# Optimization experiments

Hardware: AMD Instinct MI355X
Metric: run time of the kernel (lower is better)

Reference implementation:

```python
"""Hybrid streaming-encoder residual block: parallel token mixers with sigmoid-gated merge.

One trunk layer, repeated DEPTH times. All token mixers are chunk-causal (CHUNK = 64).
Each layer:
  adaLN modulation from the per-sequence conditioning vector c gives shift/scale/gate
  for the token-mixing sub-layer and the channel-mixing sub-layer.
  Token-mixing sub-layer on u = x*(1+scale)+shift:
    one combined input projection, columns partitioned into
      mixer A (LFM2-style short gated conv): B, C, h  -> y_A = B * causal_dwconv3(C * h)
      mixer B (DSA sparse attention): q, k, v (GQA, NoPE) + lightning indexer q_idx, k_idx, w_idx;
               each query keeps top-k keys by the indexer score among chunk-causal keys and
               attends over the gathered keys only
      branch gates g_A, g_B (per channel, from u)
    merged = sigmoid(g_A) * (y_A W_A) + sigmoid(g_B) * (y_B W_B); out = merged W_o
    x <- LayerNorm(alpha * x + (1 + gate) * out)             (DeepNorm post-norm)
  Channel-mixing sub-layer (ConvFFN gated MLP):
    [a, b] = u W_up; a = causal_dwconv3(a); y = (gelu(a) * b) W_down
    x <- LayerNorm(alpha * x + (1 + gate) * y)
Inputs: x (BATCH, SEQ, D_MODEL), c (BATCH, D_MODEL), per-layer weights stacked on a leading DEPTH axis.
Output: (BATCH, SEQ, D_MODEL).
"""
import jax, jax.numpy as jnp
from jax import lax
import numpy as np

D_MODEL = 2048
BATCH = 2
SEQ = 4096
DEPTH = 1

CHUNK = 64
CONV_W = 3
D_CONV = D_MODEL
N_HEADS = 16
N_KV_HEADS = 4
HEAD_DIM = 128
GROUP = N_HEADS // N_KV_HEADS
D_ATTN = N_HEADS * HEAD_DIM
D_KV = N_KV_HEADS * HEAD_DIM
IDX_HEADS = 16
IDX_DIM = 64
IDX_W_SCALE = (IDX_HEADS * IDX_DIM) ** -0.5
TOPK_MAX = 256
Q_BLOCK = 128
D_FF = 5632
ALPHA = (2.0 * DEPTH) ** 0.25
BETA = (8.0 * DEPTH) ** -0.25
LN_EPS = 1e-5
N_MOD = 6

_IN_SIZES = (D_CONV, D_CONV, D_CONV,
             D_ATTN, D_KV, D_KV,
             IDX_HEADS * IDX_DIM, IDX_DIM, IDX_HEADS,
             D_MODEL, D_MODEL)
D_IN = sum(_IN_SIZES)


def layer_norm(x, g, b):
    xf = x.astype(jnp.float32)
    mu = jnp.mean(xf, axis=-1, keepdims=True)
    var = jnp.mean(jnp.square(xf - mu), axis=-1, keepdims=True)
    y = (xf - mu) * lax.rsqrt(var + LN_EPS)
    return (y * g.astype(jnp.float32) + b.astype(jnp.float32)).astype(x.dtype)


def causal_dwconv(h, w):
    S = h.shape[1]
    hp = jnp.pad(h, ((0, 0), (CONV_W - 1, 0), (0, 0)))
    out = hp[:, 0:S] * w[0]
    for j in range(1, CONV_W):
        out = out + hp[:, j:j + S] * w[j]
    return out


def dsa_attention(q, k, v, q_idx, k_idx, w_idx):
    B, S = q.shape[0], q.shape[1]
    topk = min(TOPK_MAX, S // 4)
    nblk = S // Q_BLOCK
    key_pos = jnp.arange(S)
    f32 = jnp.float32
    k_idx32 = k_idx.astype(f32)

    def to_blocks(a):
        return jnp.swapaxes(a.reshape((B, nblk, Q_BLOCK) + a.shape[2:]), 0, 1)

    def block_fn(args):
        blk, qb, qib, wb = args
        q_pos = blk * Q_BLOCK + jnp.arange(Q_BLOCK)
        limit = (q_pos // CHUNK + 1) * CHUNK
        admissible = key_pos[None, :] < limit[:, None]
        dots = jnp.einsum('bqhd,bsd->bqhs', qib.astype(f32), k_idx32)
        score = jnp.einsum('bqh,bqhs->bqs', wb.astype(f32), jax.nn.relu(dots))
        score = jnp.where(admissible[None], score, -jnp.inf)
        _, sel = lax.top_k(score, topk)
        valid = sel < limit[None, :, None]
        ks = jax.vmap(lambda kb, ib: kb[ib])(k, sel)
        vs = jax.vmap(lambda vb, ib: vb[ib])(v, sel)
        qg = qb.reshape(B, Q_BLOCK, N_KV_HEADS, GROUP, HEAD_DIM)
        logits = jnp.einsum('bqngd,bqknd->bqngk', qg.astype(f32), ks.astype(f32)) * (HEAD_DIM ** -0.5)
        logits = jnp.where(valid[:, :, None, None, :], logits, -jnp.inf)
        p = jax.nn.softmax(logits, axis=-1)
        o = jnp.einsum('bqngk,bqknd->bqngd', p, vs.astype(f32))
        return o.reshape(B, Q_BLOCK, D_ATTN).astype(q.dtype)

    out = lax.map(block_fn, (jnp.arange(nblk), to_blocks(q), to_blocks(q_idx), to_blocks(w_idx)))
    return jnp.swapaxes(out, 0, 1).reshape(B, S, D_ATTN)


def setup_inputs(seed: int = 0) -> dict:
    key = jax.random.key(seed)
    ks = jax.random.split(key, 20)
    f32 = jnp.float32
    L = DEPTH

    def nrm(k, shape, scale):
        return jax.random.normal(k, shape, f32) * scale

    return {
        "x": nrm(ks[0], (BATCH, SEQ, D_MODEL), 1.0),
        "c": nrm(ks[1], (BATCH, D_MODEL), 1.0),
        "w_cond": nrm(ks[2], (L, D_MODEL, N_MOD * D_MODEL), 0.2 * D_MODEL ** -0.5),
        "b_cond": nrm(ks[3], (L, N_MOD * D_MODEL), 0.01),
        "w_in": nrm(ks[4], (L, D_MODEL, D_IN), D_MODEL ** -0.5),
        "conv_a": nrm(ks[5], (L, CONV_W, D_CONV), CONV_W ** -0.5),
        "idx_kn_g": 1.0 + nrm(ks[6], (L, IDX_DIM), 0.02),
        "idx_kn_b": nrm(ks[7], (L, IDX_DIM), 0.02),
        "w_a": nrm(ks[8], (L, D_CONV, D_MODEL), D_CONV ** -0.5),
        "w_b": nrm(ks[9], (L, D_ATTN, D_MODEL), D_ATTN ** -0.5),
        "w_o": nrm(ks[10], (L, D_MODEL, D_MODEL), BETA * D_MODEL ** -0.5),
        "ln1_g": 1.0 + nrm(ks[11], (L, D_MODEL), 0.02),
        "ln1_b": nrm(ks[12], (L, D_MODEL), 0.02),
        "w_up": nrm(ks[13], (L, D_MODEL, 2 * D_FF), D_MODEL ** -0.5),
        "conv_f": nrm(ks[14], (L, CONV_W, D_FF), CONV_W ** -0.5),
        "w_down": nrm(ks[15], (L, D_FF, D_MODEL), BETA * D_FF ** -0.5),
        "ln2_g": 1.0 + nrm(ks[16], (L, D_MODEL), 0.02),
        "ln2_b": nrm(ks[17], (L, D_MODEL), 0.02),
    }


def reference(x, c, w_cond, b_cond, w_in, conv_a, idx_kn_g, idx_kn_b, w_a, w_b, w_o,
              ln1_g, ln1_b, w_up, conv_f, w_down, ln2_g, ln2_b):
    B, S, D = x.shape
    offsets = [int(o) for o in np.cumsum(_IN_SIZES)[:-1]]
    c_act = jax.nn.silu(c)
    for l in range(DEPTH):
        mod = (jnp.einsum('bd,de->be', c_act, w_cond[l]) + b_cond[l])[:, None, :]
        sh_m, sc_m, g_m, sh_f, sc_f, g_f = jnp.split(mod, N_MOD, axis=-1)

        u = x * (1.0 + sc_m) + sh_m
        proj = jnp.einsum('bsd,de->bse', u, w_in[l])
        cb, cc, ch, q, k, v, qi, ki, wi, ga, gb = jnp.split(proj, offsets, axis=-1)

        y_a = cb * causal_dwconv(cc * ch, conv_a[l])

        ki = layer_norm(ki, idx_kn_g[l], idx_kn_b[l])
        y_b = dsa_attention(q.reshape(B, S, N_HEADS, HEAD_DIM),
                            k.reshape(B, S, N_KV_HEADS, HEAD_DIM),
                            v.reshape(B, S, N_KV_HEADS, HEAD_DIM),
                            qi.reshape(B, S, IDX_HEADS, IDX_DIM),
                            ki,
                            wi * IDX_W_SCALE)

        merged = (jax.nn.sigmoid(ga) * jnp.einsum('bsc,cd->bsd', y_a, w_a[l])
                  + jax.nn.sigmoid(gb) * jnp.einsum('bsc,cd->bsd', y_b, w_b[l]))
        mix_out = jnp.einsum('bsd,de->bse', merged, w_o[l])
        x = layer_norm(ALPHA * x + (1.0 + g_m) * mix_out, ln1_g[l], ln1_b[l])

        u = x * (1.0 + sc_f) + sh_f
        h_act, h_gate = jnp.split(jnp.einsum('bsd,df->bsf', u, w_up[l]), 2, axis=-1)
        h_act = causal_dwconv(h_act, conv_f[l])
        y = jnp.einsum('bsf,fd->bsd', jax.nn.gelu(h_act) * h_gate, w_down[l])
        x = layer_norm(ALPHA * x + (1.0 + g_f) * y, ln2_g[l], ln2_b[l])
    return x
```

## Files before the change

kernel.hip:

```cpp
#include <hip/hip_runtime.h>
#include <hip/hip_cooperative_groups.h>
#include <cstdio>
namespace cg = cooperative_groups;

#define LAS __attribute__((address_space(3)))
typedef unsigned short bf16_t;
typedef short bf16x8 __attribute__((ext_vector_type(8)));
typedef float f32x4 __attribute__((ext_vector_type(4)));
typedef float f32x16 __attribute__((ext_vector_type(16)));
typedef unsigned u32x4 __attribute__((ext_vector_type(4)));
typedef unsigned u32x2 __attribute__((ext_vector_type(2)));

#ifndef REP_P0
#define REP_P0 1
#endif
#ifndef REP_P1
#define REP_P1 1
#endif
#ifndef REP_P4
#define REP_P4 1
#endif
#ifndef REP_P5
#define REP_P5 1
#endif
constexpr int NB = 2, SEQ = 4096, DM = 2048, MT = NB * SEQ;
constexpr int NPROJ = 14592;
constexpr int DFF = 5632, NMOD = 12288;
constexpr float ALPHA = 1.189207115002721f;
constexpr float LN_EPS = 1e-5f;
constexpr int NWAVES = 8, NTHR = 512;
constexpr int LDS_BYTES = 147456;

constexpr size_t al256(size_t x) { return (x + 255) & ~(size_t)255; }
constexpr size_t WS_PART = 1u << 20;
constexpr size_t WS_MOD  = WS_PART + al256((size_t)8 * 2 * NMOD * 4);
constexpr size_t WS_WIN  = WS_MOD + al256((size_t)2 * NMOD * 4);
constexpr size_t WS_WA   = WS_WIN + (size_t)NPROJ * DM * 2;
constexpr size_t WS_WB   = WS_WA + (size_t)DM * DM * 2;
constexpr size_t WS_WO   = WS_WB + (size_t)DM * DM * 2;
constexpr size_t WS_WUP  = WS_WO + (size_t)DM * DM * 2;
constexpr size_t WS_WD   = WS_WUP + (size_t)2 * DFF * DM * 2;
constexpr size_t WS_U    = WS_WD + (size_t)DM * DFF * 2;
constexpr size_t ACT     = (size_t)MT * DM * 2;
constexpr size_t WS_CB   = WS_U + ACT;
constexpr size_t WS_CC   = WS_CB + ACT;
constexpr size_t WS_CH   = WS_CC + ACT;
constexpr size_t WS_Q    = WS_CH + ACT;
constexpr size_t WS_GA   = WS_Q + ACT;
constexpr size_t WS_GB   = WS_GA + ACT;
constexpr size_t WS_K    = WS_GB + ACT;
constexpr size_t WS_V    = WS_K + (size_t)MT * 512 * 2;
constexpr size_t WS_VT   = WS_V + (size_t)MT * 512 * 2;
constexpr size_t WS_QI   = WS_VT + (size_t)MT * 512 * 2;
constexpr size_t WS_KW   = WS_QI + (size_t)MT * 1024 * 2;
constexpr size_t WS_KIB  = WS_KW + (size_t)MT * 256 * 2;
constexpr size_t WS_WIF  = WS_KIB + (size_t)MT * 64 * 2;
constexpr size_t WS_MASK = WS_WIF + (size_t)MT * 16 * 4;
constexpr size_t WS_END  = WS_MASK + (size_t)MT * 64 * 8;
constexpr size_t WS_Z    = WS_CC;
constexpr size_t WS_HA   = WS_CB;
constexpr size_t WS_HG   = WS_CB + (size_t)MT * DFF * 2;
constexpr size_t WS_Z2   = WS_CB;
static_assert(WS_HG + (size_t)MT * DFF * 2 <= WS_K, "up-proj overlay fits in the proj region");

__device__ __forceinline__ unsigned cvt_pk_bf16(float lo, float hi) { unsigned r; asm volatile("v_cvt_pk_bf16_f32 %0, %1, %2" : "=v"(r) : "v"(lo), "v"(hi)); return r; }
__device__ __forceinline__ float bflo(unsigned w) { return __uint_as_float(w << 16); }
__device__ __forceinline__ float bfhi(unsigned w) { return __uint_as_float(w & 0xffff0000u); }
__device__ __forceinline__ float sigmoidf_(float g) { return __builtin_amdgcn_rcpf(1.0f + __expf(-g)); }
__device__ __forceinline__ float wave_sum(float v) {
#pragma unroll
    for (int o = 1; o < 64; o <<= 1) v += __shfl_xor(v, o);
    return v;
}

namespace pg8 {
constexpr int BM = 256, BK = 64, HALF = 128, HTB = HALF * BK * 2, STAGE_BYTES = 8 * HTB, NXCD = 8, WGM = 8;
__host__ __device__ __forceinline__ int lds_byte(int r, int c) { const int st = (r >> 4) * 2 + (c >> 5), rr = r & 15, cc = c & 31, ob = rr * 64 + cc * 2; return st * 1024 + (ob ^ (((ob >> 9) & 1) << 5)); }
__host__ __device__ __forceinline__ void stage_rc(int b, int& R, int& C) { const int st = b / 1024, sb = b % 1024, swz = sb ^ (((sb >> 9) & 1) << 5); R = (st >> 1) * 16 + swz / 64; C = (st & 1) * 32 + (swz % 64) / 2; }
__host__ __device__ __forceinline__ int perm32(int rho) { const int n = rho >> 4, i = rho & 15; return 8 * (i >> 2) + 4 * n + (i & 3); }
struct Unit { int pm, pn; };
struct Gemm { const bf16_t* A; const bf16_t* Bt; int M, N, K; };
struct StaticOrder {
    int nM, nN, nwg, G, c;
    __host__ __device__ void init(int M, int N, int G_, int c_) { nM = M / BM; nN = N / BM; nwg = nM * nN; G = G_; c = c_; }
    __host__ __device__ bool next(int i, Unit& u) const {
        const long L = (long)i * G + c; if (L >= nwg) return false;
        int wgid = (int)L; { const int q = nwg / NXCD, r = nwg % NXCD, xcd = wgid % NXCD, off = wgid / NXCD; wgid = (xcd < r ? xcd * (q + 1) : r * (q + 1) + (xcd - r) * q) + off; }
        const int nig = WGM * nN, gid = wgid / nig, fm = gid * WGM, gsz = (nM - fm) < WGM ? (nM - fm) : WGM;
        u.pm = fm + ((wgid % nig) % gsz); u.pn = (wgid % nig) / gsz; return true;
    }
};
template <class Epi>
__device__ __forceinline__ void gemm_phase(LAS unsigned char* lds, const Gemm g, const StaticOrder& S, const Epi& E) {
    const int tid = threadIdx.x, wid = __builtin_amdgcn_readfirstlane(tid >> 6), lane = tid & 63, wr = wid >> 2, wc = wid & 3, fr = lane & 15, fq = lane >> 4;
    const int K = g.K, nt = K / BK;
    unsigned voffA[2], voffB[2];
#pragma unroll
    for (int i = 0; i < 2; ++i) { int R, C; stage_rc(tid * 16 + i * 8192, R, C); const int Rb = (R & ~31) + perm32(R & 31);
        voffA[i] = (unsigned)(R * K + C) * 2u; voffB[i] = (unsigned)(Rb * K + C) * 2u; }
    const size_t kstep = (size_t)(BK * 2);
    const size_t hstep = (size_t)HALF * K * 2;
    const size_t tstep = 2 * hstep;
    const unsigned ldsw = (unsigned)wid * 1024u;
    const int aoff = lds_byte(wr * 64 + fr, fq * 8), boff = lds_byte(wc * 32 + fr, fq * 8);
#define PG8_SA(b, h) (((b) * 2 + (h)) * HTB)
#define PG8_SB(b, h) ((4 + (b) * 2 + (h)) * HTB)
#define PG8_STAGE(bufoff, gbase, voff) do { _Pragma("unroll") for (int _i = 0; _i < 2; ++_i) \
        __builtin_amdgcn_global_load_lds((const unsigned*)((const char*)(gbase) + (voff)[_i]), (LAS unsigned*)(lds + (bufoff) + ldsw + _i * 8192), 16, 0, 0); } while (0)
#define PG8_LDA(dst, b, h) do { _Pragma("unroll") for (int m = 0; m < 4; ++m) _Pragma("unroll") for (int k = 0; k < 2; ++k) dst[m][k] = *(const LAS bf16x8*)(lds + PG8_SA(b, h) + aoff + m * 2048 + k * 1024); } while (0)
#define PG8_LDB(dst, b, h) do { _Pragma("unroll") for (int n = 0; n < 2; ++n) _Pragma("unroll") for (int k = 0; k < 2; ++k) dst[n][k] = *(const LAS bf16x8*)(lds + PG8_SB(b, h) + boff + n * 2048 + k * 1024); } while (0)
#define PG8_MMA(ai, bj, At, Bt) do { __builtin_amdgcn_s_setprio(1); _Pragma("unroll") for (int m = 0; m < 4; ++m) _Pragma("unroll") for (int n = 0; n < 2; ++n) _Pragma("unroll") for (int k = 0; k < 2; ++k) \
        acc[ai][bj][m][n] = __builtin_amdgcn_mfma_f32_16x16x32_bf16(Bt[n][k], At[m][k], acc[ai][bj][m][n], 0, 0, 0); __builtin_amdgcn_s_setprio(0); } while (0)
#define PG8_WAIT_V(n) asm volatile("s_waitcnt vmcnt(" #n ")" ::: "memory")
#define PG8_WAIT_L(n) asm volatile("s_waitcnt lgkmcnt(" #n ")" ::: "memory")
#define PG8_BAR __builtin_amdgcn_s_barrier()
#define PG8_SCHED __builtin_amdgcn_sched_barrier(0)
    Unit cur, nxt; int ui = 0;
    if (!S.next(0, cur)) return;
    f32x4 acc[2][2][4][2];
#pragma unroll
    for (int a = 0; a < 2; ++a)
#pragma unroll
        for (int b = 0; b < 2; ++b)
#pragma unroll
            for (int m = 0; m < 4; ++m)
#pragma unroll
                for (int n = 0; n < 2; ++n) acc[a][b][m][n] = (f32x4){0.f, 0.f, 0.f, 0.f};
    bf16x8 At[4][2], B0[2][2], B1[2][2];
    const char* cA = (const char*)g.A + (size_t)cur.pm * tstep; const char* cB = (const char*)g.Bt + (size_t)cur.pn * tstep;
    PG8_STAGE(PG8_SB(0, 0), cB, voffB); PG8_STAGE(PG8_SA(0, 0), cA, voffA); PG8_STAGE(PG8_SB(0, 1), cB + hstep, voffB); PG8_STAGE(PG8_SA(0, 1), cA + hstep, voffA);
    if (wr == 1) PG8_BAR;
    PG8_WAIT_V(4); PG8_BAR;
    PG8_STAGE(PG8_SB(1, 0), cB + kstep, voffB); PG8_STAGE(PG8_SA(1, 0), cA + kstep, voffA); PG8_STAGE(PG8_SB(1, 1), cB + hstep + kstep, voffB);
    PG8_WAIT_V(6); PG8_BAR;
    for (;;) {
        const bool has_next = S.next(ui + 1, nxt);
        const char* nA = has_next ? (const char*)g.A + (size_t)nxt.pm * tstep : cA; const char* nB = has_next ? (const char*)g.Bt + (size_t)nxt.pn * tstep : cB;
        for (int t = 0; t < nt; t += 2) {
            const bool last = (t == nt - 2);
            const char* a1 = cA + (size_t)(t + 1) * kstep;
            const char* a2 = last ? nA : cA + (size_t)(t + 2) * kstep; const char* b2 = last ? nB : cB + (size_t)(t + 2) * kstep;
            const char* a3 = a2 + kstep; const char* b3 = b2 + kstep;
            PG8_LDB(B0, 0, 0); PG8_SCHED; PG8_LDA(At, 0, 0); PG8_STAGE(PG8_SA(1, 1), a1 + hstep, voffA);
            PG8_WAIT_L(8); PG8_BAR; PG8_WAIT_L(0); PG8_MMA(0, 0, At, B0); PG8_BAR; PG8_SCHED;
            PG8_LDB(B1, 0, 1); PG8_STAGE(PG8_SB(0, 0), b2, voffB);
            PG8_BAR; PG8_WAIT_L(0); PG8_MMA(0, 1, At, B1); PG8_BAR;
            PG8_LDA(At, 0, 1); PG8_STAGE(PG8_SA(0, 0), a2, voffA);
            PG8_BAR; PG8_WAIT_L(0); PG8_MMA(1, 0, At, B0); PG8_BAR; PG8_SCHED;
            PG8_STAGE(PG8_SB(0, 1), b2 + hstep, voffB);
            PG8_WAIT_V(6); PG8_BAR; PG8_MMA(1, 1, At, B1); PG8_BAR;
            PG8_LDB(B0, 1, 0); PG8_SCHED; PG8_LDA(At, 1, 0); PG8_STAGE(PG8_SA(0, 1), a2 + hstep, voffA);
            PG8_WAIT_L(8); PG8_BAR; PG8_WAIT_L(0); PG8_MMA(0, 0, At, B0); PG8_BAR; PG8_SCHED;
            PG8_LDB(B1, 1, 1); PG8_STAGE(PG8_SB(1, 0), b3, voffB);
            PG8_BAR; PG8_WAIT_L(0); PG8_MMA(0, 1, At, B1); PG8_BAR;
            PG8_LDA(At, 1, 1); PG8_STAGE(PG8_SA(1, 0), a3, voffA);
            PG8_BAR; PG8_WAIT_L(0); PG8_MMA(1, 0, At, B0); PG8_BAR; PG8_SCHED;
            PG8_STAGE(PG8_SB(1, 1), b3 + hstep, voffB);
            PG8_WAIT_V(6); PG8_BAR; PG8_MMA(1, 1, At, B1); PG8_BAR;
        }
        E(acc, cur, wr, wc, fr, fq);
        if (!has_next) break;
#pragma unroll
        for (int a = 0; a < 2; ++a)
#pragma unroll
            for (int b = 0; b < 2; ++b)
#pragma unroll
                for (int m = 0; m < 4; ++m)
#pragma unroll
                    for (int n = 0; n < 2; ++n) acc[a][b][m][n] = (f32x4){0.f, 0.f, 0.f, 0.f};
        cur = nxt; cA = nA; cB = nB; ++ui;
    }
    PG8_WAIT_V(0);
    if (wr == 0) PG8_BAR;
    PG8_BAR;
#undef PG8_SA
#undef PG8_SB
#undef PG8_STAGE
#undef PG8_LDA
#undef PG8_LDB
#undef PG8_MMA
#undef PG8_WAIT_V
#undef PG8_WAIT_L
#undef PG8_BAR
#undef PG8_SCHED
}
}

typedef f32x4 AccT[2][2][4][2];
#define EPI_LOOP_BEGIN \
    _Pragma("unroll") for (int ai = 0; ai < 2; ++ai) _Pragma("unroll") for (int m = 0; m < 4; ++m) { \
        const int row = u.pm * 256 + ai * 128 + wr * 64 + m * 16 + fr; \
        _Pragma("unroll") for (int bj = 0; bj < 2; ++bj) { const int ct = bj * 128 + wc * 32 + 8 * fq;   \
            const f32x4 v0 = acc[ai][bj][m][0], v1 = acc[ai][bj][m][1];
#define EPI_LOOP_END } }

struct EpiProj {
    unsigned char* ws;
    __device__ __forceinline__ void operator()(const AccT& acc, const pg8::Unit& u, int wr, int wc, int fr, int fq) const {
        const int pn = u.pn; bf16_t* base; int ld, c0;
        if (pn < 8)       { base = (bf16_t*)(ws + WS_CB); ld = 2048; c0 = pn * 256; }
        else if (pn < 16) { base = (bf16_t*)(ws + WS_CC); ld = 2048; c0 = (pn - 8) * 256; }
        else if (pn < 24) { base = (bf16_t*)(ws + WS_CH); ld = 2048; c0 = (pn - 16) * 256; }
        else if (pn < 32) { base = (bf16_t*)(ws + WS_Q);  ld = 2048; c0 = (pn - 24) * 256; }
        else if (pn < 34) { base = (bf16_t*)(ws + WS_K);  ld = 512;  c0 = (pn - 32) * 256; }
        else if (pn < 36) { base = (bf16_t*)(ws + WS_V);  ld = 512;  c0 = (pn - 34) * 256; }
        else if (pn < 40) { base = (bf16_t*)(ws + WS_QI); ld = 1024; c0 = (pn - 36) * 256; }
        else if (pn < 48) { base = (bf16_t*)(ws + WS_GA); ld = 2048; c0 = (pn - 40) * 256; }
        else if (pn < 56) { base = (bf16_t*)(ws + WS_GB); ld = 2048; c0 = (pn - 48) * 256; }
        else              { base = (bf16_t*)(ws + WS_KW); ld = 256;  c0 = 0; }
        EPI_LOOP_BEGIN
            u32x4 w; w.x = cvt_pk_bf16(v0[0], v0[1]); w.y = cvt_pk_bf16(v0[2], v0[3]); w.z = cvt_pk_bf16(v1[0], v1[1]); w.w = cvt_pk_bf16(v1[2], v1[3]);
            *(u32x4*)(base + (size_t)row * ld + c0 + ct) = w;
        EPI_LOOP_END
    }
};
struct EpiUp {
    bf16_t* HA; bf16_t* HG;
    __device__ __forceinline__ void operator()(const AccT& acc, const pg8::Unit& u, int wr, int wc, int fr, int fq) const {
        bf16_t* base = (u.pn < 22) ? HA : HG; const int c0 = (u.pn < 22 ? u.pn : u.pn - 22) * 256;
        EPI_LOOP_BEGIN
            u32x4 w; w.x = cvt_pk_bf16(v0[0], v0[1]); w.y = cvt_pk_bf16(v0[2], v0[3]); w.z = cvt_pk_bf16(v1[0], v1[1]); w.w = cvt_pk_bf16(v1[2], v1[3]);
            *(u32x4*)(base + (size_t)row * DFF + c0 + ct) = w;
        EPI_LOOP_END
    }
};
struct EpiGate1 {
    const bf16_t* G; float* TMP;
    __device__ __forceinline__ void operator()(const AccT& acc, const pg8::Unit& u, int wr, int wc, int fr, int fq) const {
        EPI_LOOP_BEGIN
            const size_t off = (size_t)row * DM + u.pn * 256 + ct;
            const u32x4 g = *(const u32x4*)(G + off);
            f32x4 o0, o1;
            o0[0] = sigmoidf_(bflo(g.x)) * v0[0]; o0[1] = sigmoidf_(bfhi(g.x)) * v0[1]; o0[2] = sigmoidf_(bflo(g.y)) * v0[2]; o0[3] = sigmoidf_(bfhi(g.y)) * v0[3];
            o1[0] = sigmoidf_(bflo(g.z)) * v1[0]; o1[1] = sigmoidf_(bfhi(g.z)) * v1[1]; o1[2] = sigmoidf_(bflo(g.w)) * v1[2]; o1[3] = sigmoidf_(bfhi(g.w)) * v1[3];
            *(f32x4*)(TMP + off) = o0; *(f32x4*)(TMP + off + 4) = o1;
        EPI_LOOP_END
    }
};
struct EpiGate2 {
    const bf16_t* G; const float* TMP; bf16_t* OUT;
    __device__ __forceinline__ void operator()(const AccT& acc, const pg8::Unit& u, int wr, int wc, int fr, int fq) const {
        EPI_LOOP_BEGIN
            const size_t off = (size_t)row * DM + u.pn * 256 + ct;
            const u32x4 g = *(const u32x4*)(G + off);
            const f32x4 t0 = *(const f32x4*)(TMP + off), t1 = *(const f32x4*)(TMP + off + 4);
            f32x4 o0, o1;
            o0[0] = t0[0] + sigmoidf_(bflo(g.x)) * v0[0]; o0[1] = t0[1] + sigmoidf_(bfhi(g.x)) * v0[1]; o0[2] = t0[2] + sigmoidf_(bflo(g.y)) * v0[2]; o0[3] = t0[3] + sigmoidf_(bfhi(g.y)) * v0[3];
            o1[0] = t1[0] + sigmoidf_(bflo(g.z)) * v1[0]; o1[1] = t1[1] + sigmoidf_(bfhi(g.z)) * v1[1]; o1[2] = t1[2] + sigmoidf_(bflo(g.w)) * v1[2]; o1[3] = t1[3] + sigmoidf_(bfhi(g.w)) * v1[3];
            u32x4 w; w.x = cvt_pk_bf16(o0[0], o0[1]); w.y = cvt_pk_bf16(o0[2], o0[3]); w.z = cvt_pk_bf16(o1[0], o1[1]); w.w = cvt_pk_bf16(o1[2], o1[3]);
            *(u32x4*)(OUT + off) = w;
        EPI_LOOP_END
    }
};
struct EpiRes {
    const float* X; const float* gmod  ; float* Z;
    __device__ __forceinline__ void operator()(const AccT& acc, const pg8::Unit& u, int wr, int wc, int fr, int fq) const {
        const float* gm = gmod + (u.pm >= 16 ? NMOD : 0) + u.pn * 256;
        EPI_LOOP_BEGIN
            const size_t off = (size_t)row * DM + u.pn * 256 + ct;
            const f32x4 x0 = *(const f32x4*)(X + off), x1 = *(const f32x4*)(X + off + 4);
            const f32x4 g0 = *(const f32x4*)(gm + ct), g1 = *(const f32x4*)(gm + ct + 4);
            f32x4 o0, o1;
#pragma unroll
            for (int j = 0; j < 4; ++j) { o0[j] = ALPHA * x0[j] + (1.0f + g0[j]) * v0[j]; o1[j] = ALPHA * x1[j] + (1.0f + g1[j]) * v1[j]; }
            *(f32x4*)(Z + off) = o0; *(f32x4*)(Z + off + 4) = o1;
        EPI_LOOP_END
    }
};

template <bool WIN>
__device__ __forceinline__ void transpose_item(const float* W, int K, int N, int NP, bf16_t* WT, LAS unsigned* scr, int item, int lane) {
    const int nblk = NP / 64, kb = item / nblk, nb = item % nblk, k0 = 64 * kb, n0 = 64 * nb;
    const int cl = lane & 15, kr = lane >> 4;
    const int np = n0 + 4 * cl; int sc = np; bool valid = true;
    if (WIN) {
        if (np < 10240) sc = np;
        else if (np < 12288) sc = 10320 + (np - 10240);
        else if (np < 14336) sc = 12368 + (np - 12288);
        else if (np < 14416) sc = 10240 + (np - 14336);
        else { valid = false; sc = 0; }
    }
    const float* src = W + (size_t)(k0 + 2 * kr) * N + sc;
    f32x4 va[8], vb[8];
#pragma unroll
    for (int i = 0; i < 8; ++i) {
        va[i] = *(const f32x4*)(src + (size_t)(8 * i) * N); vb[i] = *(const f32x4*)(src + (size_t)(8 * i + 1) * N);
        if (WIN && !valid) { va[i] = (f32x4){0.f, 0.f, 0.f, 0.f}; vb[i] = va[i]; } }
#pragma unroll
    for (int i = 0; i < 8; ++i)
#pragma unroll
        for (int j = 0; j < 4; ++j) scr[(4 * i + kr) * 65 + 4 * cl + j] = cvt_pk_bf16(va[i][j], vb[i][j]);
    asm volatile("s_waitcnt lgkmcnt(0)" ::: "memory");
    const int c = lane & 7;
#pragma unroll
    for (int j = 0; j < 8; ++j) { const int n = (lane >> 3) + 8 * j; const LAS unsigned* s = scr + (4 * c) * 65 + n;
        u32x4 o; o.x = s[0]; o.y = s[65]; o.z = s[130]; o.w = s[195];
        *(u32x4*)(WT + (size_t)(n0 + n) * K + k0 + 8 * c) = o; }
    asm volatile("s_waitcnt lgkmcnt(0)" ::: "memory");
}
__device__ __forceinline__ void transpose_rest(const float* w_a, const float* w_b, const float* w_o, const float* w_up, const float* w_down,
                                               bf16_t* WA_T, bf16_t* WB_T, bf16_t* WO_T, bf16_t* WUP_T, bf16_t* WD_T, LAS unsigned* scr, int w, int nw, int lane) {
    constexpr int I_SQ = 32 * 32, I_UP = 32 * 176, I_DN = 88 * 32;
    for (int it = w; it < 3 * I_SQ + I_UP + I_DN; it += nw) {
        int r = it;
        if (r < I_SQ) { transpose_item<false>(w_a, DM, DM, DM, WA_T, scr, r, lane); continue; } r -= I_SQ;
        if (r < I_SQ) { transpose_item<false>(w_b, DM, DM, DM, WB_T, scr, r, lane); continue; } r -= I_SQ;
        if (r < I_SQ) { transpose_item<false>(w_o, DM, DM, DM, WO_T, scr, r, lane); continue; } r -= I_SQ;
        if (r < I_UP) { transpose_item<false>(w_up, DM, 2 * DFF, 2 * DFF, WUP_T, scr, r, lane); continue; } r -= I_UP;
        transpose_item<false>(w_down, DFF, DM, DM, WD_T, scr, r, lane);
    }
}

#define XB_TMO      128
#define XB_XCNT(j)  (256  + 64 * (j))
#define XB_XSUB(j)  (1280 + 64 * (j))
#define XB_XGEN(j)  (2304 + 64 * (j))
#define XB_TOP      3328
#define XB_TOPGEN   3392
#define XCD_BAR_WORDS 3456
#define XB_SPIN_CAP (1u << 20)
__device__ __forceinline__ unsigned xb_ld(unsigned* p)              { return __hip_atomic_load(p, __ATOMIC_RELAXED, __HIP_MEMORY_SCOPE_AGENT); }
__device__ __forceinline__ unsigned xb_add(unsigned* p, unsigned v) { return __hip_atomic_fetch_add(p, v, __ATOMIC_RELAXED, __HIP_MEMORY_SCOPE_AGENT); }
__device__ __forceinline__ unsigned xb_xcc_id() { return (unsigned)__builtin_amdgcn_s_getreg((3 << 11) | 20) & 0xFu; }
#define XB_SPIN(cond, bar) do { unsigned _sp = 0; while (cond) { __builtin_amdgcn_s_sleep(1); \
    if ((++_sp & 255u) == 0u) { if (xb_ld(&(bar)[XB_TMO])) break; if (_sp > XB_SPIN_CAP) { atomicAdd(&(bar)[XB_TMO], 1u); break; } } } } while (0)
struct XcdBarrier { unsigned* bar; unsigned x; volatile LAS unsigned* st; };
__device__ __forceinline__ XcdBarrier xcd_barrier_post(unsigned* bar, volatile LAS unsigned* st) {
    XcdBarrier b; b.bar = bar; b.x = xb_xcc_id(); b.st = st;
    if (threadIdx.x == 0) (void)xb_add(&bar[XB_XCNT(b.x)], 1u);
    return b;
}
__device__ __forceinline__ void xcd_barrier_complete(unsigned* bar, unsigned x, unsigned& nloc, unsigned& nx) {
    const unsigned G = gridDim.x * gridDim.y * gridDim.z;
    unsigned sum, cnt, mine, sp = 0u;
    for (;;) {
        sum = 0u; cnt = 0u; mine = 0u;
#pragma unroll
        for (unsigned j = 0; j < 16; ++j) { const unsigned c = xb_ld(&bar[XB_XCNT(j)]); sum += c; cnt += (c > 0u) ? 1u : 0u; mine = (j == x) ? c : mine; }
        if (sum == G) break;
        __builtin_amdgcn_s_sleep(1);
        if ((++sp & 255u) == 0u) { if (xb_ld(&bar[XB_TMO])) break; if (sp > XB_SPIN_CAP) { atomicAdd(&bar[XB_TMO], 1u); break; } }
    }
    nloc = mine > 0u ? mine : 1u; nx = cnt > 0u ? cnt : 1u;
}
__device__ __forceinline__ void xcd_barrier(const XcdBarrier& b) {
    asm volatile("s_waitcnt vmcnt(0)" ::: "memory");
    __syncthreads();
    if (threadIdx.x == 0) {
        unsigned* bar = b.bar;
        __builtin_amdgcn_s_waitcnt(0);
        unsigned nloc = b.st[0], nx = b.st[1];
        if (nloc == 0u) { xcd_barrier_complete(bar, b.x, nloc, nx); b.st[0] = nloc; b.st[1] = nx; }
        const unsigned old = xb_add(&bar[XB_XSUB(b.x)], 1u);
        const unsigned gen = old / nloc;
        if (old + 1u == (gen + 1u) * nloc) {
            __builtin_amdgcn_fence(__ATOMIC_RELEASE, "agent");
            asm volatile("s_waitcnt vmcnt(0)" ::: "memory");
            const unsigned og = xb_add(&bar[XB_TOP], 1u);
            const unsigned tg = og / nx;
            if (og + 1u == (tg + 1u) * nx) xb_add(&bar[XB_TOPGEN], 1u);
            else XB_SPIN(xb_ld(&bar[XB_TOPGEN]) == tg, bar);
            __builtin_amdgcn_fence(__ATOMIC_ACQUIRE, "agent");
            xb_add(&bar[XB_XGEN(b.x)], 1u);
            asm volatile("s_waitcnt vmcnt(0)" ::: "memory");
        } else {
            XB_SPIN(xb_ld(&bar[XB_XGEN(b.x)]) == gen, bar);
            __builtin_amdgcn_fence(__ATOMIC_ACQUIRE, "agent");
            asm volatile("s_waitcnt vmcnt(0)" ::: "memory");
        }
    }
    __syncthreads();
}

struct Args { const float* in[18]; float* out; unsigned char* ws; };

__global__ void __launch_bounds__(NTHR, 2) fwd_megakernel(Args args) {
    extern __shared__ __attribute__((aligned(16))) unsigned char lds_raw[];
    LAS unsigned char* lds = (LAS unsigned char*)lds_raw;
    cg::grid_group grid = cg::this_grid();
    const int tid = threadIdx.x, lane = tid & 63, wave = __builtin_amdgcn_readfirstlane(tid >> 6);
    const int G = gridDim.x, bx = blockIdx.x;
    const int vcu = (G % 8 == 0) ? (bx % 8) * (G / 8) + bx / 8 : bx;
    const int gw = vcu * NWAVES + wave, NGW = G * NWAVES;
    const int gtid = vcu * NTHR + tid, NGT = G * NTHR;

    const float* x = args.in[0]; const float* cvec = args.in[1]; const float* w_cond = args.in[2]; const float* b_cond = args.in[3];
    const float* w_in = args.in[4]; const float* conv_a = args.in[5]; const float* kn_g = args.in[6]; const float* kn_b = args.in[7];
    const float* w_a = args.in[8]; const float* w_b = args.in[9]; const float* w_o = args.in[10]; const float* ln1_g = args.in[11]; const float* ln1_b = args.in[12];
    const float* w_up = args.in[13]; const float* conv_f = args.in[14]; const float* w_down = args.in[15]; const float* ln2_g = args.in[16]; const float* ln2_b = args.in[17];
    float* out = args.out; unsigned char* ws = args.ws;
    float* PART = (float*)(ws + WS_PART); float* MOD = (float*)(ws + WS_MOD);
    bf16_t* WIN_T = (bf16_t*)(ws + WS_WIN); bf16_t* WA_T = (bf16_t*)(ws + WS_WA); bf16_t* WB_T = (bf16_t*)(ws + WS_WB); bf16_t* WO_T = (bf16_t*)(ws + WS_WO);
    bf16_t* WUP_T = (bf16_t*)(ws + WS_WUP); bf16_t* WD_T = (bf16_t*)(ws + WS_WD);
    bf16_t* U = (bf16_t*)(ws + WS_U);
    bf16_t* CB = (bf16_t*)(ws + WS_CB); bf16_t* CC = (bf16_t*)(ws + WS_CC); bf16_t* CH = (bf16_t*)(ws + WS_CH); bf16_t* Q = (bf16_t*)(ws + WS_Q);
    bf16_t* GA = (bf16_t*)(ws + WS_GA); bf16_t* GB = (bf16_t*)(ws + WS_GB); bf16_t* KB = (bf16_t*)(ws + WS_K); bf16_t* VB = (bf16_t*)(ws + WS_V);
    bf16_t* VT = (bf16_t*)(ws + WS_VT); bf16_t* QI = (bf16_t*)(ws + WS_QI); bf16_t* KW = (bf16_t*)(ws + WS_KW); bf16_t* KIB = (bf16_t*)(ws + WS_KIB);
    float* WIF = (float*)(ws + WS_WIF); unsigned long long* MASK = (unsigned long long*)(ws + WS_MASK);
    float* Z = (float*)(ws + WS_Z); float* Z2 = (float*)(ws + WS_Z2); bf16_t* HA = (bf16_t*)(ws + WS_HA); bf16_t* HG = (bf16_t*)(ws + WS_HG);
    float* X1 = out; float* TMP = out;
    unsigned* BARW = (unsigned*)ws;
    volatile LAS unsigned* bst = (volatile LAS unsigned*)(lds + 131072);
    if (tid < 2) bst[tid] = 0u;
    if (bx == 0) for (int i = tid; i < XCD_BAR_WORDS; i += NTHR) __hip_atomic_store(BARW + i, 0u, __ATOMIC_RELAXED, __HIP_MEMORY_SCOPE_AGENT);

    for (int rep_ = 0; rep_ < REP_P0; ++rep_) {
    {
        LAS float* cact = (LAS float*)lds;
        for (int i = tid; i < 2 * DM; i += NTHR) { const float c = cvec[i]; cact[i] = c / (1.0f + __expf(-c)); }
        __syncthreads();
        for (int item = gw; item < 8 * 192; item += NGW) {
            const int kc = item / 192, cb = item % 192, col = cb * 64 + (lane & 15) * 4, kq = lane >> 4;
            f32x4 a0 = {0.f, 0.f, 0.f, 0.f}, a1 = {0.f, 0.f, 0.f, 0.f};
            const float* wp = w_cond + (size_t)(kc * 256 + kq) * NMOD + col;
#pragma unroll 8
            for (int i = 0; i < 64; ++i) { const f32x4 w = *(const f32x4*)(wp + (size_t)(4 * i) * NMOD); const int k = kc * 256 + kq + 4 * i;
                const float s0 = cact[k], s1 = cact[DM + k]; a0 += s0 * w; a1 += s1 * w; }
#pragma unroll
            for (int j = 0; j < 4; ++j) { a0[j] += __shfl_xor(a0[j], 16); a0[j] += __shfl_xor(a0[j], 32); a1[j] += __shfl_xor(a1[j], 16); a1[j] += __shfl_xor(a1[j], 32); }
            if (lane < 16) { *(f32x4*)(PART + (size_t)(kc * 2 + 0) * NMOD + col) = a0; *(f32x4*)(PART + (size_t)(kc * 2 + 1) * NMOD + col) = a1; }
        }
        LAS unsigned* scr = (LAS unsigned*)(lds + 16384 + wave * 8448);
        for (int it = gw; it < 32 * (NPROJ / 64); it += NGW) transpose_item<true>(w_in, DM, 14416, NPROJ, WIN_T, scr, it, lane);
    }
    __syncthreads();
    }
    grid.sync();
    const XcdBarrier xbar = xcd_barrier_post(BARW, bst);

    for (int rep_ = 0; rep_ < REP_P1; ++rep_) {
    {
        for (int idx = gtid; idx < 2 * NMOD; idx += NGT) { const int b = idx / NMOD, e = idx % NMOD; float s = b_cond[e];
#pragma unroll
            for (int kc = 0; kc < 8; ++kc) s += PART[(size_t)(kc * 2 + b) * NMOD + e];
            MOD[idx] = s; }
        for (int rb = vcu; rb < MT / 32; rb += G) {
            const int b = rb >> 7, col = (tid & 255) * 8, r0 = rb * 32 + (tid >> 8) * 16;
            f32x4 sh0 = *(const f32x4*)(b_cond + col), sh1 = *(const f32x4*)(b_cond + col + 4), sc0 = *(const f32x4*)(b_cond + DM + col), sc1 = *(const f32x4*)(b_cond + DM + col + 4);
#pragma unroll
            for (int kc = 0; kc < 8; ++kc) { const float* p = PART + (size_t)(kc * 2 + b) * NMOD + col;
                sh0 += *(const f32x4*)(p); sh1 += *(const f32x4*)(p + 4); sc0 += *(const f32x4*)(p + DM); sc1 += *(const f32x4*)(p + DM + 4); }
#pragma unroll 4
            for (int r = 0; r < 16; ++r) { const size_t off = (size_t)(r0 + r) * DM + col;
                const f32x4 x0 = *(const f32x4*)(x + off), x1 = *(const f32x4*)(x + off + 4);
                f32x4 u0, u1;
#pragma unroll
                for (int j = 0; j < 4; ++j) { u0[j] = x0[j] * (1.0f + sc0[j]) + sh0[j]; u1[j] = x1[j] * (1.0f + sc1[j]) + sh1[j]; }
                u32x4 w; w.x = cvt_pk_bf16(u0[0], u0[1]); w.y = cvt_pk_bf16(u0[2], u0[3]); w.z = cvt_pk_bf16(u1[0], u1[1]); w.w = cvt_pk_bf16(u1[2], u1[3]);
                *(u32x4*)(U + off) = w; }
        }
    }
    xcd_barrier(xbar);
    }

    {
        pg8::Gemm g{U, WIN_T, MT, NPROJ, DM}; pg8::StaticOrder S; S.init(MT, NPROJ, G, bx);
        { pg8::Unit tu; const int nfull = (MT / 256) * (NPROJ / 256) - 7 * G;
          if (nfull > 0 && nfull < G && !S.next(7, tu)) { LAS unsigned* scr = (LAS unsigned*)(lds + wave * 8448);
              transpose_rest(w_a, w_b, w_o, w_up, w_down, WA_T, WB_T, WO_T, WUP_T, WD_T, scr, (bx - nfull) * NWAVES + wave, (G - nfull) * NWAVES, lane); }
          else if (!(nfull > 0 && nfull < G)) { LAS unsigned* scr = (LAS unsigned*)(lds + wave * 8448);
              transpose_rest(w_a, w_b, w_o, w_up, w_down, WA_T, WB_T, WO_T, WUP_T, WD_T, scr, gw, NGW, lane); } }
        __syncthreads();
        EpiProj E{ws};
        pg8::gemm_phase<EpiProj>(lds, g, S, E);
    }
    xcd_barrier(xbar);

    {
        for (int un = gtid; un < (MT / 16) * 256; un += NGT) {
            const int cg8 = un & 255, rb = un >> 8, col = cg8 * 8, m0 = rb * 16, t0 = m0 & (SEQ - 1);
            float w0[8], w1[8], w2[8], p1[8], p2[8];
#pragma unroll
            for (int j = 0; j < 8; ++j) { w0[j] = conv_a[col + j]; w1[j] = conv_a[DM + col + j]; w2[j] = conv_a[2 * DM + col + j]; p1[j] = 0.f; p2[j] = 0.f; }
            if (t0 != 0) {
                const u32x4 c2 = *(const u32x4*)(CC + (size_t)(m0 - 2) * DM + col), h2 = *(const u32x4*)(CH + (size_t)(m0 - 2) * DM + col);
                const u32x4 c1 = *(const u32x4*)(CC + (size_t)(m0 - 1) * DM + col), h1 = *(const u32x4*)(CH + (size_t)(m0 - 1) * DM + col);
#pragma unroll
                for (int j = 0; j < 4; ++j) { p2[2 * j] = bflo(c2[j]) * bflo(h2[j]); p2[2 * j + 1] = bfhi(c2[j]) * bfhi(h2[j]); p1[2 * j] = bflo(c1[j]) * bflo(h1[j]); p1[2 * j + 1] = bfhi(c1[j]) * bfhi(h1[j]); }
            }
#pragma unroll 4
            for (int r = 0; r < 16; ++r) { const size_t off = (size_t)(m0 + r) * DM + col;
                const u32x4 cc = *(const u32x4*)(CC + off), ch = *(const u32x4*)(CH + off), cb = *(const u32x4*)(CB + off);
                float p0[8], y[8];
#pragma unroll
                for (int j = 0; j < 4; ++j) { p0[2 * j] = bflo(cc[j]) * bflo(ch[j]); p0[2 * j + 1] = bfhi(cc[j]) * bfhi(ch[j]); }
#pragma unroll
                for (int j = 0; j < 8; ++j) { const float cv = w0[j] * p2[j] + w1[j] * p1[j] + w2[j] * p0[j]; const float cbv = (j & 1) ? bfhi(cb[j >> 1]) : bflo(cb[j >> 1]); y[j] = cbv * cv; p2[j] = p1[j]; p1[j] = p0[j]; }
                u32x4 w; w.x = cvt_pk_bf16(y[0], y[1]); w.y = cvt_pk_bf16(y[2], y[3]); w.z = cvt_pk_bf16(y[4], y[5]); w.w = cvt_pk_bf16(y[6], y[7]);
                *(u32x4*)(CB + off) = w; }
        }
        for (int un = vcu; un < NB * 4 * 64; un += G) {
            const int sb = un & 63, n = (un >> 6) & 3, b = un >> 8;
            LAS unsigned short* tl = (LAS unsigned short*)lds;
            __syncthreads();
#pragma unroll
            for (int j = 0; j < 2; ++j) { const int q = tid + 512 * j, row = q >> 4, ch = q & 15;
                const u32x4 v = *(const u32x4*)(VB + (size_t)(b * SEQ + sb * 64 + row) * 512 + n * 128 + ch * 8);
                LAS unsigned* d = (LAS unsigned*)(tl + row * 130 + ch * 8); d[0] = v.x; d[1] = v.y; d[2] = v.z; d[3] = v.w; }
            __syncthreads();
#pragma unroll
            for (int j = 0; j < 2; ++j) { const int q = tid + 512 * j, s8 = q & 7, d = q >> 3;
                unsigned e[8];
#pragma unroll
                for (int k = 0; k < 8; ++k) e[k] = tl[(s8 * 8 + k) * 130 + d];
                u32x4 w; w.x = e[0] | (e[1] << 16); w.y = e[2] | (e[3] << 16); w.z = e[4] | (e[5] << 16); w.w = e[6] | (e[7] << 16);
                *(u32x4*)(VT + ((size_t)((b * 4 + n) * 128 + d)) * SEQ + sb * 64 + s8 * 8) = w; }
        }
        __syncthreads();
        for (int m = gtid; m < MT; m += NGT) {
            float v[64]; float s = 0.f;
#pragma unroll
            for (int j = 0; j < 8; ++j) { const u32x4 w = *(const u32x4*)(KW + (size_t)m * 256 + j * 8);
#pragma unroll
                for (int k = 0; k < 4; ++k) { v[j * 8 + 2 * k] = bflo(w[k]); v[j * 8 + 2 * k + 1] = bfhi(w[k]); } }
#pragma unroll
            for (int j = 0; j < 64; ++j) s += v[j];
            const float mu = s * (1.0f / 64.0f); float s2 = 0.f;
#pragma unroll
            for (int j = 0; j < 64; ++j) { v[j] -= mu; s2 += v[j] * v[j]; }
            const float rstd = rsqrtf(s2 * (1.0f / 64.0f) + LN_EPS);
#pragma unroll
            for (int j = 0; j < 8; ++j) { u32x4 w;
#pragma unroll
                for (int k = 0; k < 4; ++k) { const int e = j * 8 + 2 * k; w[k] = cvt_pk_bf16(v[e] * rstd * kn_g[e] + kn_b[e], v[e + 1] * rstd * kn_g[e + 1] + kn_b[e + 1]); }
                *(u32x4*)(KIB + (size_t)m * 64 + j * 8) = w; }
#pragma unroll
            for (int j = 0; j < 2; ++j) { const u32x4 w = *(const u32x4*)(KW + (size_t)m * 256 + 64 + j * 8);
                f32x4 a, b2; a[0] = bflo(w.x); a[1] = bfhi(w.x); a[2] = bflo(w.y); a[3] = bfhi(w.y); b2[0] = bflo(w.z); b2[1] = bfhi(w.z); b2[2] = bflo(w.w); b2[3] = bfhi(w.w);
                *(f32x4*)(WIF + (size_t)m * 16 + j * 8) = a; *(f32x4*)(WIF + (size_t)m * 16 + j * 8 + 4) = b2; }
        }
    }
    xcd_barrier(xbar);

    for (int rep_ = 0; rep_ < REP_P4; ++rep_) {
    for (int blk = vcu; blk < 256; blk += G) {
        const int c0 = blk >> 2, jt = (blk & 3) * 8 + wave;
        for (int r = 0; r < 4; ++r) {
            const int b = r & 1, hh = r >> 1, tok = jt + 32 * hh, c = hh ? 63 - c0 : c0;
            const int m = b * SEQ + 64 * c + tok, nblk = c + 1, ntile = (nblk + 3) >> 2;
            const int kk = lane & 15, quad = lane >> 4;
            const bf16_t* qp = QI + (size_t)m * 1024 + kk * 64 + quad * 8;
            const bf16x8 a0 = *(const bf16x8*)(qp), a1 = *(const bf16x8*)(qp + 32);
            const f32x4 w4 = *(const f32x4*)(WIF + (size_t)m * 16 + quad * 4);
            const bool b0 = (lane & 16) != 0, b1 = (lane & 32) != 0;
            unsigned sc[64];
            const bf16_t* ksrc = KIB + (size_t)(b * SEQ) * 64 + (size_t)tid * 8;
            int kdst[4];
#pragma unroll
            for (int j = 0; j < 4; ++j) { const int q = tid + 512 * j, key = q >> 3, ch = q & 7; kdst[j] = key * 128 + ((ch ^ (key & 7)) << 4); }
            const int rd0 = kk * 128 + (((quad) ^ (kk & 7)) << 4), rd1 = kk * 128 + (((quad + 4) ^ (kk & 7)) << 4);
            u32x4 pf[4];
#pragma unroll
            for (int j = 0; j < 4; ++j) pf[j] = *(const u32x4*)(ksrc + (size_t)j * 4096);
#pragma unroll
            for (int j = 0; j < 4; ++j) *(LAS u32x4*)(lds + kdst[j]) = pf[j];
            __syncthreads();
#pragma unroll
            for (int tile = 0; tile < 16; ++tile) {
                if (tile < ntile) {
                    const int buf = (tile & 1) * 32768;
                    const bool more = (tile + 1 < ntile);
                    if (more) {
#pragma unroll
                        for (int j = 0; j < 4; ++j) pf[j] = *(const u32x4*)(ksrc + (size_t)(tile + 1) * 16384 + (size_t)j * 4096); }
#pragma unroll
                    for (int ii = 0; ii < 4; ++ii) {
                        const int i = 4 * tile + ii;
                        float v[4];
#pragma unroll
                        for (int g = 0; g < 4; ++g) {
                            const LAS unsigned char* kp = lds + buf + (64 * ii + 16 * g) * 128;
                            const bf16x8 k0 = *(const LAS bf16x8*)(kp + rd0), k1 = *(const LAS bf16x8*)(kp + rd1);
                            f32x4 acc = {0.f, 0.f, 0.f, 0.f};
                            acc = __builtin_amdgcn_mfma_f32_16x16x32_bf16(a0, k0, acc, 0, 0, 0);
                            acc = __builtin_amdgcn_mfma_f32_16x16x32_bf16(a1, k1, acc, 0, 0, 0);
                            v[g] = w4[0] * fmaxf(acc[0], 0.f) + w4[1] * fmaxf(acc[1], 0.f) + w4[2] * fmaxf(acc[2], 0.f) + w4[3] * fmaxf(acc[3], 0.f);
                        }
                        const float s0 = b0 ? v[0] : v[1], s1 = b0 ? v[2] : v[3];
                        const float r0 = __shfl_xor(s0, 16), r1 = __shfl_xor(s1, 16);
                        const float t0 = (b0 ? v[1] : v[0]) + r0, t1 = (b0 ? v[3] : v[2]) + r1;
                        const float s2 = b1 ? t0 : t1;
                        const float r2 = __shfl_xor(s2, 32);
                        const float fin = (b1 ? t1 : t0) + r2;
                        const unsigned ub = __float_as_uint(fin);
                        const unsigned key = (ub & 0x80000000u) ? ~ub : (ub | 0x80000000u);
                        sc[i] = (i < nblk) ? key : 0u;
                    }
                    if (more) { const int nb2 = ((tile + 1) & 1) * 32768;
#pragma unroll
                        for (int j = 0; j < 4; ++j) *(LAS u32x4*)(lds + nb2 + kdst[j]) = pf[j]; }
                    __syncthreads();
                } else {
#pragma unroll
                    for (int ii = 0; ii < 4; ++ii) sc[4 * tile + ii] = 0u;
                }
            }
            unsigned long long myword = 0ull;
            if (nblk <= 4) {
                if (lane < nblk) myword = ~0ull;
            } else {
                unsigned T = 0u;
                for (int bit = 31; bit >= 0; --bit) {
                    const unsigned cand = T | (1u << bit);
                    int cnt = 0;
#pragma unroll
                    for (int g8 = 0; g8 < 8; ++g8) {
                        if (g8 * 8 < nblk) {
#pragma unroll
                            for (int e = 0; e < 8; ++e) cnt += __popcll(__ballot(sc[g8 * 8 + e] >= cand));
                        }
                    }
                    if (cnt >= 256) T = cand;
                }
                int cgt = 0;
#pragma unroll
                for (int i = 0; i < 64; ++i) cgt += __popcll(__ballot(sc[i] > T));
                int need = 256 - cgt;
#pragma unroll
                for (int i = 0; i < 64; ++i) {
                    if (i < nblk) {
                        const unsigned long long gt = __ballot(sc[i] > T), eq = __ballot(sc[i] == T);
                        unsigned long long sel = 0ull;
                        if (eq != 0ull && need > 0) {
                            const int ne = __popcll(eq);
                            if (ne <= need) { sel = eq; need -= ne; }
                            else { unsigned long long tmp = eq; for (int k = 0; k < need; ++k) { const unsigned long long low = tmp & (0ull - tmp); sel |= low; tmp ^= low; } need = 0; }
                        }
                        const unsigned long long word = gt | sel;
                        if (lane == i) myword = word;
                    }
                }
            }
            MASK[(size_t)m * 64 + lane] = myword;
        }
    }
    xcd_barrier(xbar);
    }

    for (int rep_ = 0; rep_ < REP_P5; ++rep_) {
    for (int it0 = vcu; it0 < 256; it0 += G) {
        const int cc0 = it0 & 31, n = (it0 >> 5) & 3, b = it0 >> 7;
        for (int half = 0; half < 2; ++half) {
            const int c = half ? 63 - cc0 : cc0, nblk = c + 1;
            const int h = lane >> 5, r = lane & 31;
            const int hq = 4 * n + (wave >> 1), th = wave & 1;
            const int mq = b * SEQ + 64 * c + 32 * th + r;
            bf16x8 qf[8];
            { const bf16_t* qp = Q + (size_t)mq * DM + hq * 128 + 8 * h;
#pragma unroll
              for (int ks = 0; ks < 8; ++ks) qf[ks] = *(const bf16x8*)(qp + ks * 16); }
            f32x16 o[4];
#pragma unroll
            for (int dt = 0; dt < 4; ++dt)
#pragma unroll
                for (int i = 0; i < 16; ++i) o[dt][i] = 0.f;
            float mrun = -INFINITY, lrun = 0.f;
            const int kq0 = tid, kq1 = tid + 512;
            const bf16_t* ksrc0 = KB + (size_t)(b * SEQ + (kq0 >> 4)) * 512 + n * 128 + (kq0 & 15) * 8;
            const bf16_t* ksrc1 = KB + (size_t)(b * SEQ + (kq1 >> 4)) * 512 + n * 128 + (kq1 & 15) * 8;
            const int kd0 = (kq0 >> 4) * 272 + (kq0 & 15) * 16, kd1 = (kq1 >> 4) * 272 + (kq1 & 15) * 16;
            const bf16_t* vsrc0 = VT + ((size_t)((b * 4 + n) * 128 + (kq0 >> 3))) * SEQ + (kq0 & 7) * 8;
            const bf16_t* vsrc1 = VT + ((size_t)((b * 4 + n) * 128 + (kq1 >> 3))) * SEQ + (kq1 & 7) * 8;
            const int vd0 = 17408 + (kq0 >> 3) * 136 + (kq0 & 7) * 16, vd1 = 17408 + (kq1 >> 3) * 136 + (kq1 & 7) * 16;
            u32x4 pk0, pk1, pv0, pv1;
            pk0 = *(const u32x4*)(ksrc0); pk1 = *(const u32x4*)(ksrc1); pv0 = *(const u32x4*)(vsrc0); pv1 = *(const u32x4*)(vsrc1);
            {
                *(LAS u32x4*)(lds + kd0) = pk0; *(LAS u32x4*)(lds + kd1) = pk1;
                *(LAS u32x2*)(lds + vd0) = (u32x2){pv0.x, pv0.y}; *(LAS u32x2*)(lds + vd0 + 8) = (u32x2){pv0.z, pv0.w};
                *(LAS u32x2*)(lds + vd1) = (u32x2){pv1.x, pv1.y}; *(LAS u32x2*)(lds + vd1 + 8) = (u32x2){pv1.z, pv1.w};
            }
            __syncthreads();
            const unsigned long long* mrow = MASK + (size_t)mq * 64;
            for (int kt = 0; kt < nblk; ++kt) {
                const int buf = (kt & 1) * 34816;
                const bool more = (kt + 1 < nblk);
                if (more) { const size_t ko = (size_t)(kt + 1) * 64 * 512, vo = (size_t)(kt + 1) * 64;
                    pk0 = *(const u32x4*)(ksrc0 + ko); pk1 = *(const u32x4*)(ksrc1 + ko); pv0 = *(const u32x4*)(vsrc0 + vo); pv1 = *(const u32x4*)(vsrc1 + vo); }
                const unsigned long long mw = mrow[kt];
                f32x16 st[2];
#pragma unroll
                for (int sub = 0; sub < 2; ++sub) {
#pragma unroll
                    for (int i = 0; i < 16; ++i) st[sub][i] = 0.f;
                    const LAS unsigned char* kb = lds + buf + (32 * sub + r) * 272 + h * 16;
#pragma unroll
                    for (int ks = 0; ks < 8; ++ks) { const bf16x8 kf = *(const LAS bf16x8*)(kb + ks * 32);
                        st[sub] = __builtin_amdgcn_mfma_f32_32x32x16_bf16(kf, qf[ks], st[sub], 0, 0, 0); }
                }
                constexpr float CSC = 0.08838834764831845f * 1.4426950408889634f;
                float mx = -INFINITY;
#pragma unroll
                for (int sub = 0; sub < 2; ++sub) { const unsigned w = (unsigned)(sub ? (mw >> 32) : (mw & 0xffffffffull)) >> (4 * h);
#pragma unroll
                    for (int i = 0; i < 16; ++i) { const int pos = (i & 3) + 8 * (i >> 2);
                        const float sv = ((w >> pos) & 1u) ? st[sub][i] * CSC : -INFINITY; st[sub][i] = sv; mx = fmaxf(mx, sv); } }
                mx = fmaxf(mx, __shfl_xor(mx, 32));
                const float mnew = fmaxf(mrun, mx), msafe = (mnew == -INFINITY) ? 0.f : mnew;
                const float alpha = __builtin_amdgcn_exp2f(mrun - msafe);
                float ls = 0.f;
#pragma unroll
                for (int sub = 0; sub < 2; ++sub)
#pragma unroll
                    for (int i = 0; i < 16; ++i) { const float p = __builtin_amdgcn_exp2f(st[sub][i] - msafe); st[sub][i] = p; ls += p; }
                lrun = lrun * alpha + ls; mrun = mnew;
#pragma unroll
                for (int dt = 0; dt < 4; ++dt)
#pragma unroll
                    for (int i = 0; i < 16; ++i) o[dt][i] *= alpha;
#pragma unroll
                for (int sub = 0; sub < 2; ++sub)
#pragma unroll
                    for (int s = 0; s < 2; ++s) {
                        u32x4 pw; pw.x = cvt_pk_bf16(st[sub][8 * s + 0], st[sub][8 * s + 1]); pw.y = cvt_pk_bf16(st[sub][8 * s + 2], st[sub][8 * s + 3]);
                        pw.z = cvt_pk_bf16(st[sub][8 * s + 4], st[sub][8 * s + 5]); pw.w = cvt_pk_bf16(st[sub][8 * s + 6], st[sub][8 * s + 7]);
                        const bf16x8 pf = __builtin_bit_cast(bf16x8, pw);
#pragma unroll
                        for (int dt = 0; dt < 4; ++dt) {
                            const LAS unsigned char* vp = lds + buf + 17408 + (32 * dt + r) * 136 + (32 * sub + 16 * s + 4 * h) * 2;
                            const u32x2 lo = *(const LAS u32x2*)(vp), hi = *(const LAS u32x2*)(vp + 16);
                            const u32x4 vw = {lo.x, lo.y, hi.x, hi.y};
                            o[dt] = __builtin_amdgcn_mfma_f32_32x32x16_bf16(__builtin_bit_cast(bf16x8, vw), pf, o[dt], 0, 0, 0);
                        }
                    }
                if (more) { const int nb2 = ((kt + 1) & 1) * 34816;
                    *(LAS u32x4*)(lds + nb2 + kd0) = pk0; *(LAS u32x4*)(lds + nb2 + kd1) = pk1;
                    *(LAS u32x2*)(lds + nb2 + vd0) = (u32x2){pv0.x, pv0.y}; *(LAS u32x2*)(lds + nb2 + vd0 + 8) = (u32x2){pv0.z, pv0.w};
                    *(LAS u32x2*)(lds + nb2 + vd1) = (u32x2){pv1.x, pv1.y}; *(LAS u32x2*)(lds + nb2 + vd1 + 8) = (u32x2){pv1.z, pv1.w}; }
                __syncthreads();
            }
            const float ltot = lrun + __shfl_xor(lrun, 32);
            const float inv = 1.0f / ltot;
            bf16_t* op = (rep_ + 1 < REP_P5 ? (bf16_t*)Z : Q) + (size_t)mq * DM + hq * 128 + 4 * h;
#pragma unroll
            for (int dt = 0; dt < 4; ++dt)
#pragma unroll
                for (int g4 = 0; g4 < 4; ++g4) {
                    u32x2 w; w.x = cvt_pk_bf16(o[dt][4 * g4 + 0] * inv, o[dt][4 * g4 + 1] * inv); w.y = cvt_pk_bf16(o[dt][4 * g4 + 2] * inv, o[dt][4 * g4 + 3] * inv);
                    *(u32x2*)(op + 32 * dt + 8 * g4) = w; }
        }
    }
    xcd_barrier(xbar);
    }

    {
        pg8::StaticOrder S; S.init(MT, DM, G, bx);
        { pg8::Gemm g{CB, WA_T, MT, DM, DM}; EpiGate1 E{GA, TMP}; pg8::gemm_phase<EpiGate1>(lds, g, S, E); }
        { pg8::Gemm g{Q, WB_T, MT, DM, DM}; EpiGate2 E{GB, TMP, U}; pg8::gemm_phase<EpiGate2>(lds, g, S, E); }
    }
    xcd_barrier(xbar);

    {
        pg8::Gemm g{U, WO_T, MT, DM, DM}; pg8::StaticOrder S; S.init(MT, DM, G, bx);
        EpiRes E{x, MOD + 2 * DM, Z};
        pg8::gemm_phase<EpiRes>(lds, g, S, E);
    }
    xcd_barrier(xbar);

    for (int m = gw; m < MT; m += NGW) {
        const int b = m >> 12;
        const float* zr = Z + (size_t)m * DM;
        f32x4 v[8]; float s = 0.f;
#pragma unroll
        for (int j = 0; j < 8; ++j) { v[j] = *(const f32x4*)(zr + j * 256 + lane * 4); s += (v[j][0] + v[j][1]) + (v[j][2] + v[j][3]); }
        const float mu = wave_sum(s) * (1.0f / DM); float s2 = 0.f;
#pragma unroll
        for (int j = 0; j < 8; ++j) { v[j] = v[j] - mu; s2 += (v[j][0] * v[j][0] + v[j][1] * v[j][1]) + (v[j][2] * v[j][2] + v[j][3] * v[j][3]); }
        const float rstd = rsqrtf(wave_sum(s2) * (1.0f / DM) + LN_EPS);
        const float* shf = MOD + (size_t)b * NMOD + 3 * DM; const float* scf = MOD + (size_t)b * NMOD + 4 * DM;
#pragma unroll
        for (int j = 0; j < 8; ++j) { const int col = j * 256 + lane * 4;
            const f32x4 gg = *(const f32x4*)(ln1_g + col), bb = *(const f32x4*)(ln1_b + col), sc4 = *(const f32x4*)(scf + col), sh4 = *(const f32x4*)(shf + col);
            f32x4 y, uu;
#pragma unroll
            for (int k = 0; k < 4; ++k) { y[k] = v[j][k] * rstd * gg[k] + bb[k]; uu[k] = y[k] * (1.0f + sc4[k]) + sh4[k]; }
            *(f32x4*)(X1 + (size_t)m * DM + col) = y;
            u32x2 w; w.x = cvt_pk_bf16(uu[0], uu[1]); w.y = cvt_pk_bf16(uu[2], uu[3]);
            *(u32x2*)(U + (size_t)m * DM + col) = w; }
    }
    xcd_barrier(xbar);

    {
        pg8::Gemm g{U, WUP_T, MT, 2 * DFF, DM}; pg8::StaticOrder S; S.init(MT, 2 * DFF, G, bx);
        EpiUp E{HA, HG};
        pg8::gemm_phase<EpiUp>(lds, g, S, E);
    }
    xcd_barrier(xbar);

    for (int un = gtid; un < (MT / 16) * (DFF / 8); un += NGT) {
        const int cg8 = un % (DFF / 8), rb = un / (DFF / 8), col = cg8 * 8, m0 = rb * 16, t0 = m0 & (SEQ - 1);
        float w0[8], w1[8], w2[8], p1[8], p2[8];
#pragma unroll
        for (int j = 0; j < 8; ++j) { w0[j] = conv_f[col + j]; w1[j] = conv_f[DFF + col + j]; w2[j] = conv_f[2 * DFF + col + j]; p1[j] = 0.f; p2[j] = 0.f; }
        if (t0 != 0) {
            const u32x4 a2 = *(const u32x4*)(HA + (size_t)(m0 - 2) * DFF + col), a1 = *(const u32x4*)(HA + (size_t)(m0 - 1) * DFF + col);
#pragma unroll
            for (int j = 0; j < 4; ++j) { p2[2 * j] = bflo(a2[j]); p2[2 * j + 1] = bfhi(a2[j]); p1[2 * j] = bflo(a1[j]); p1[2 * j + 1] = bfhi(a1[j]); }
        }
#pragma unroll 4
        for (int r = 0; r < 16; ++r) { const size_t off = (size_t)(m0 + r) * DFF + col;
            const u32x4 a = *(const u32x4*)(HA + off), gt = *(const u32x4*)(HG + off);
            float p0[8], y[8];
#pragma unroll
            for (int j = 0; j < 4; ++j) { p0[2 * j] = bflo(a[j]); p0[2 * j + 1] = bfhi(a[j]); }
#pragma unroll
            for (int j = 0; j < 8; ++j) { const float cv = w0[j] * p2[j] + w1[j] * p1[j] + w2[j] * p0[j];
                const float inner = 0.7978845608028654f * (cv + 0.044715f * cv * cv * cv);
                const float ge = cv * __builtin_amdgcn_rcpf(1.0f + __expf(-2.0f * inner));
                const float gv = (j & 1) ? bfhi(gt[j >> 1]) : bflo(gt[j >> 1]); y[j] = ge * gv; p2[j] = p1[j]; p1[j] = p0[j]; }
            u32x4 w; w.x = cvt_pk_bf16(y[0], y[1]); w.y = cvt_pk_bf16(y[2], y[3]); w.z = cvt_pk_bf16(y[4], y[5]); w.w = cvt_pk_bf16(y[6], y[7]);
            *(u32x4*)(HG + off) = w; }
    }
    xcd_barrier(xbar);

    {
        pg8::Gemm g{HG, WD_T, MT, DM, DFF}; pg8::StaticOrder S; S.init(MT, DM, G, bx);
        EpiRes E{X1, MOD + 5 * DM, Z2};
        pg8::gemm_phase<EpiRes>(lds, g, S, E);
    }
    xcd_barrier(xbar);

    for (int m = gw; m < MT; m += NGW) {
        const float* zr = Z2 + (size_t)m * DM;
        f32x4 v[8]; float s = 0.f;
#pragma unroll
        for (int j = 0; j < 8; ++j) { v[j] = *(const f32x4*)(zr + j * 256 + lane * 4); s += (v[j][0] + v[j][1]) + (v[j][2] + v[j][3]); }
        const float mu = wave_sum(s) * (1.0f / DM); float s2 = 0.f;
#pragma unroll
        for (int j = 0; j < 8; ++j) { v[j] = v[j] - mu; s2 += (v[j][0] * v[j][0] + v[j][1] * v[j][1]) + (v[j][2] * v[j][2] + v[j][3] * v[j][3]); }
        const float rstd = rsqrtf(wave_sum(s2) * (1.0f / DM) + LN_EPS);
#pragma unroll
        for (int j = 0; j < 8; ++j) { const int col = j * 256 + lane * 4;
            const f32x4 gg = *(const f32x4*)(ln2_g + col), bb = *(const f32x4*)(ln2_b + col);
            f32x4 y;
#pragma unroll
            for (int k = 0; k < 4; ++k) y[k] = v[j][k] * rstd * gg[k] + bb[k];
            *(f32x4*)(out + (size_t)m * DM + col) = y; }
    }
}

extern "C" void kernel_launch(void* const* d_in, const int* in_sizes, int n_in, void* d_out, int out_size, void* d_ws, size_t ws_size, hipStream_t stream) {
    static int grid_blocks = 0;
    if (grid_blocks == 0) {
        if (n_in != 18 || ws_size < WS_END) { fprintf(stderr, "kernel_launch: unexpected n_in %d or ws_size %zu (< %zu)\n", n_in, ws_size, (size_t)WS_END); grid_blocks = -1; return; }
        int dev = 0, cus = 0, per_cu = 0;
        hipGetDevice(&dev);
        hipDeviceGetAttribute(&cus, hipDeviceAttributeMultiprocessorCount, dev);
        if (hipFuncSetAttribute((const void*)fwd_megakernel, hipFuncAttributeMaxDynamicSharedMemorySize, LDS_BYTES) != hipSuccess) { fprintf(stderr, "kernel_launch: hipFuncSetAttribute failed\n"); grid_blocks = -1; return; }
        hipOccupancyMaxActiveBlocksPerMultiprocessor(&per_cu, (const void*)fwd_megakernel, NTHR, LDS_BYTES);
        if (per_cu < 1) { fprintf(stderr, "kernel_launch: occupancy query says %d\n", per_cu); per_cu = 1; }
        (void)hipGetLastError();
        grid_blocks = cus * per_cu;
    }
    if (grid_blocks < 0) return;
    Args a{};
    for (int i = 0; i < 18; ++i) a.in[i] = (const float*)d_in[i];
    a.out = (float*)d_out; a.ws = (unsigned char*)d_ws;
    void* kargs[] = {&a};
    hipError_t e = hipLaunchCooperativeKernel((const void*)fwd_megakernel, dim3(grid_blocks), dim3(NTHR), kargs, LDS_BYTES, stream);
    if (e != hipSuccess) fprintf(stderr, "cooperative launch failed: %s (grid %d)\n", hipGetErrorString(e), grid_blocks);
}
```

Measured before the change: 1.896 ms.

## Fuse FFN conv+GELU into up-proj epilogue, restructure indexer scoring and attention loop

The FFN up-projection weights are interleaved so each output tile holds matching act and gate columns. The causal depthwise conv, GELU and gating then run in the GEMM epilogue using DPP row shifts, with boundary rows saved to a small side buffer and fixed up in a separate pass. This removes the HA round-trip through memory. The indexer scoring now handles two queries per wave, writes scores to a global buffer with triple-buffered key prefetch, and uses permlane swaps for its reductions. The attention loop prefetches the mask word, skips the output rescale when the running max is unchanged, and adds sched_group_barrier hints. The workspace is re-laid out to fit the score buffer, which adds memory traffic and overlay risk.

```diff
diff --git a/kernel.hip b/kernel.hip
--- a/kernel.hip
+++ b/kernel.hip
@@ -19,6 +19,9 @@
 #endif
 #ifndef REP_P4
 #define REP_P4 1
+#endif
+#ifndef REP_P4B
+#define REP_P4B 1
 #endif
 #ifndef REP_P5
 #define REP_P5 1
@@ -34,18 +37,18 @@
 constexpr size_t al256(size_t x) { return (x + 255) & ~(size_t)255; }
 constexpr size_t WS_PART = 1u << 20;
 constexpr size_t WS_MOD  = WS_PART + al256((size_t)8 * 2 * NMOD * 4);
-constexpr size_t WS_WIN  = WS_MOD + al256((size_t)2 * NMOD * 4);
-constexpr size_t WS_WA   = WS_WIN + (size_t)NPROJ * DM * 2;
+constexpr size_t ACT     = (size_t)MT * DM * 2;
+constexpr size_t WS_WA   = WS_MOD + al256((size_t)2 * NMOD * 4);
 constexpr size_t WS_WB   = WS_WA + (size_t)DM * DM * 2;
 constexpr size_t WS_WO   = WS_WB + (size_t)DM * DM * 2;
 constexpr size_t WS_WUP  = WS_WO + (size_t)DM * DM * 2;
 constexpr size_t WS_WD   = WS_WUP + (size_t)2 * DFF * DM * 2;
-constexpr size_t WS_U    = WS_WD + (size_t)DM * DFF * 2;
-constexpr size_t ACT     = (size_t)MT * DM * 2;
-constexpr size_t WS_CB   = WS_U + ACT;
-constexpr size_t WS_CC   = WS_CB + ACT;
+constexpr size_t WS_WIN  = WS_WD + (size_t)DM * DFF * 2;
+constexpr size_t WS_U    = WS_WIN + (size_t)NPROJ * DM * 2;
+constexpr size_t WS_CC   = WS_U + ACT;
 constexpr size_t WS_CH   = WS_CC + ACT;
-constexpr size_t WS_Q    = WS_CH + ACT;
+constexpr size_t WS_CB   = WS_CH + ACT;
+constexpr size_t WS_Q    = WS_CB + ACT;
 constexpr size_t WS_GA   = WS_Q + ACT;
 constexpr size_t WS_GB   = WS_GA + ACT;
 constexpr size_t WS_K    = WS_GB + ACT;
@@ -57,11 +60,13 @@
 constexpr size_t WS_WIF  = WS_KIB + (size_t)MT * 64 * 2;
 constexpr size_t WS_MASK = WS_WIF + (size_t)MT * 16 * 4;
 constexpr size_t WS_END  = WS_MASK + (size_t)MT * 64 * 8;
+constexpr size_t WS_SCB  = WS_WIN;
 constexpr size_t WS_Z    = WS_CC;
-constexpr size_t WS_HA   = WS_CB;
-constexpr size_t WS_HG   = WS_CB + (size_t)MT * DFF * 2;
-constexpr size_t WS_Z2   = WS_CB;
+constexpr size_t WS_HA   = WS_CC;
+constexpr size_t WS_HG   = WS_CC + (size_t)MT * DFF * 2;
+constexpr size_t WS_Z2   = WS_CC;
 static_assert(WS_HG + (size_t)MT * DFF * 2 <= WS_K, "up-proj overlay fits in the proj region");
+static_assert(WS_SCB + (size_t)MT * SEQ * 4 <= WS_CB, "score buffer fits in WIN|U|CC|CH");
 
 __device__ __forceinline__ unsigned cvt_pk_bf16(float lo, float hi) { unsigned r; asm volatile("v_cvt_pk_bf16_f32 %0, %1, %2" : "=v"(r) : "v"(lo), "v"(hi)); return r; }
 __device__ __forceinline__ float bflo(unsigned w) { return __uint_as_float(w << 16); }
@@ -214,14 +219,49 @@
         EPI_LOOP_END
     }
 };
+__device__ __forceinline__ float dpp_ror1(float x) { return __builtin_bit_cast(float, __builtin_amdgcn_update_dpp(0, __builtin_bit_cast(int, x), 0x121, 0xf, 0xf, false)); }
+__device__ __forceinline__ float dpp_ror2(float x) { return __builtin_bit_cast(float, __builtin_amdgcn_update_dpp(0, __builtin_bit_cast(int, x), 0x122, 0xf, 0xf, false)); }
+__device__ __forceinline__ float gelu_tanh_(float v) { const float inner = 0.7978845608028654f * (v + 0.044715f * v * v * v); return v * __builtin_amdgcn_rcpf(1.0f + __expf(-2.0f * inner)); }
 struct EpiUp {
-    bf16_t* HA; bf16_t* HG;
+    bf16_t* HH; float* SA  ; float* SG  ; const float* cw  ;
     __device__ __forceinline__ void operator()(const AccT& acc, const pg8::Unit& u, int wr, int wc, int fr, int fq) const {
-        bf16_t* base = (u.pn < 22) ? HA : HG; const int c0 = (u.pn < 22 ? u.pn : u.pn - 22) * 256;
-        EPI_LOOP_BEGIN
-            u32x4 w; w.x = cvt_pk_bf16(v0[0], v0[1]); w.y = cvt_pk_bf16(v0[2], v0[3]); w.z = cvt_pk_bf16(v1[0], v1[1]); w.w = cvt_pk_bf16(v1[2], v1[3]);
-            *(u32x4*)(base + (size_t)row * DFF + c0 + ct) = w;
-        EPI_LOOP_END
+        const int c0 = u.pn * 128 + wc * 32 + 8 * fq;
+        float w0[8], w1[8], w2[8];
+        { const f32x4 a = *(const f32x4*)(cw + c0), b = *(const f32x4*)(cw + c0 + 4), c = *(const f32x4*)(cw + DFF + c0), d = *(const f32x4*)(cw + DFF + c0 + 4),
+                      e = *(const f32x4*)(cw + 2 * DFF + c0), f = *(const f32x4*)(cw + 2 * DFF + c0 + 4);
+#pragma unroll
+          for (int j = 0; j < 4; ++j) { w0[j] = a[j]; w0[4 + j] = b[j]; w1[j] = c[j]; w1[4 + j] = d[j]; w2[j] = e[j]; w2[4 + j] = f[j]; } }
+#pragma unroll
+        for (int ai = 0; ai < 2; ++ai) {
+            float pr1[8], pr2[8];
+#pragma unroll
+            for (int e = 0; e < 8; ++e) { pr1[e] = 0.f; pr2[e] = 0.f; }
+#pragma unroll
+            for (int m = 0; m < 4; ++m) {
+                const int row = u.pm * 256 + ai * 128 + wr * 64 + m * 16 + fr;
+                float y[8];
+#pragma unroll
+                for (int e = 0; e < 8; ++e) {
+                    const float a = acc[ai][0][m][e >> 2][e & 3], g = acc[ai][1][m][e >> 2][e & 3];
+                    const float r1 = dpp_ror1(a), r2 = dpp_ror2(a);
+                    const float p1 = (fr >= 1) ? r1 : pr1[e], p2 = (fr >= 2) ? r2 : pr2[e];
+                    pr1[e] = r1; pr2[e] = r2;
+                    y[e] = gelu_tanh_(w0[e] * p2 + w1[e] * p1 + w2[e] * a) * g;
+                }
+                u32x4 w; w.x = cvt_pk_bf16(y[0], y[1]); w.y = cvt_pk_bf16(y[2], y[3]); w.z = cvt_pk_bf16(y[4], y[5]); w.w = cvt_pk_bf16(y[6], y[7]);
+                *(u32x4*)(HH + (size_t)row * DFF + c0) = w;
+                if (m == 0 && fr < 2) {
+                    const int gi = row >> 6;
+                    float* sa = SA + ((size_t)(gi * 4 + 2 + fr)) * DFF + c0; float* sg = SG + ((size_t)(gi * 2 + fr)) * DFF + c0;
+                    *(f32x4*)(sa) = acc[ai][0][m][0]; *(f32x4*)(sa + 4) = acc[ai][0][m][1]; *(f32x4*)(sg) = acc[ai][1][m][0]; *(f32x4*)(sg + 4) = acc[ai][1][m][1];
+                }
+                if (m == 3 && fr >= 14) {
+                    const int gi = (row >> 6) + 1;
+                    float* sa = SA + ((size_t)(gi * 4 + (fr - 14))) * DFF + c0;
+                    *(f32x4*)(sa) = acc[ai][0][m][0]; *(f32x4*)(sa + 4) = acc[ai][0][m][1];
+                }
+            }
+        }
     }
 };
 struct EpiGate1 {
@@ -268,12 +308,13 @@
     }
 };
 
-template <bool WIN>
+template <int WIN>
 __device__ __forceinline__ void transpose_item(const float* W, int K, int N, int NP, bf16_t* WT, LAS unsigned* scr, int item, int lane) {
     const int nblk = NP / 64, kb = item / nblk, nb = item % nblk, k0 = 64 * kb, n0 = 64 * nb;
     const int cl = lane & 15, kr = lane >> 4;
     const int np = n0 + 4 * cl; int sc = np; bool valid = true;
-    if (WIN) {
+    if (WIN == 2) { const int tile = np >> 8, within = np & 255; sc = (within < 128) ? (128 * tile + within) : (DFF + 128 * tile + (within - 128)); }
+    if (WIN == 1) {
         if (np < 10240) sc = np;
         else if (np < 12288) sc = 10320 + (np - 10240);
         else if (np < 14336) sc = 12368 + (np - 12288);
@@ -285,7 +326,7 @@
 #pragma unroll
     for (int i = 0; i < 8; ++i) {
         va[i] = *(const f32x4*)(src + (size_t)(8 * i) * N); vb[i] = *(const f32x4*)(src + (size_t)(8 * i + 1) * N);
-        if (WIN && !valid) { va[i] = (f32x4){0.f, 0.f, 0.f, 0.f}; vb[i] = va[i]; } }
+        if (WIN == 1 && !valid) { va[i] = (f32x4){0.f, 0.f, 0.f, 0.f}; vb[i] = va[i]; } }
 #pragma unroll
     for (int i = 0; i < 8; ++i)
 #pragma unroll
@@ -303,11 +344,11 @@
     constexpr int I_SQ = 32 * 32, I_UP = 32 * 176, I_DN = 88 * 32;
     for (int it = w; it < 3 * I_SQ + I_UP + I_DN; it += nw) {
         int r = it;
-        if (r < I_SQ) { transpose_item<false>(w_a, DM, DM, DM, WA_T, scr, r, lane); continue; } r -= I_SQ;
-        if (r < I_SQ) { transpose_item<false>(w_b, DM, DM, DM, WB_T, scr, r, lane); continue; } r -= I_SQ;
-        if (r < I_SQ) { transpose_item<false>(w_o, DM, DM, DM, WO_T, scr, r, lane); continue; } r -= I_SQ;
-        if (r < I_UP) { transpose_item<false>(w_up, DM, 2 * DFF, 2 * DFF, WUP_T, scr, r, lane); continue; } r -= I_UP;
-        transpose_item<false>(w_down, DFF, DM, DM, WD_T, scr, r, lane);
+        if (r < I_SQ) { transpose_item<0>(w_a, DM, DM, DM, WA_T, scr, r, lane); continue; } r -= I_SQ;
+        if (r < I_SQ) { transpose_item<0>(w_b, DM, DM, DM, WB_T, scr, r, lane); continue; } r -= I_SQ;
+        if (r < I_SQ) { transpose_item<0>(w_o, DM, DM, DM, WO_T, scr, r, lane); continue; } r -= I_SQ;
+        if (r < I_UP) { transpose_item<2>(w_up, DM, 2 * DFF, 2 * DFF, WUP_T, scr, r, lane); continue; } r -= I_UP;
+        transpose_item<0>(w_down, DFF, DM, DM, WD_T, scr, r, lane);
     }
 }
 
@@ -396,8 +437,8 @@
     bf16_t* CB = (bf16_t*)(ws + WS_CB); bf16_t* CC = (bf16_t*)(ws + WS_CC); bf16_t* CH = (bf16_t*)(ws + WS_CH); bf16_t* Q = (bf16_t*)(ws + WS_Q);
     bf16_t* GA = (bf16_t*)(ws + WS_GA); bf16_t* GB = (bf16_t*)(ws + WS_GB); bf16_t* KB = (bf16_t*)(ws + WS_K); bf16_t* VB = (bf16_t*)(ws + WS_V);
     bf16_t* VT = (bf16_t*)(ws + WS_VT); bf16_t* QI = (bf16_t*)(ws + WS_QI); bf16_t* KW = (bf16_t*)(ws + WS_KW); bf16_t* KIB = (bf16_t*)(ws + WS_KIB);
-    float* WIF = (float*)(ws + WS_WIF); unsigned long long* MASK = (unsigned long long*)(ws + WS_MASK);
-    float* Z = (float*)(ws + WS_Z); float* Z2 = (float*)(ws + WS_Z2); bf16_t* HA = (bf16_t*)(ws + WS_HA); bf16_t* HG = (bf16_t*)(ws + WS_HG);
+    float* WIF = (float*)(ws + WS_WIF); unsigned long long* MASK = (unsigned long long*)(ws + WS_MASK); unsigned* SCB = (unsigned*)(ws + WS_SCB);
+    float* Z = (float*)(ws + WS_Z); float* Z2 = (float*)(ws + WS_Z2); bf16_t* HG = (bf16_t*)(ws + WS_HG); float* SA = (float*)(ws + WS_HA); float* SG = (float*)(ws + WS_HA + (size_t)129 * 4 * DFF * 4);
     float* X1 = out; float* TMP = out;
     unsigned* BARW = (unsigned*)ws;
     volatile LAS unsigned* bst = (volatile LAS unsigned*)(lds + 131072);
@@ -421,7 +462,7 @@
             if (lane < 16) { *(f32x4*)(PART + (size_t)(kc * 2 + 0) * NMOD + col) = a0; *(f32x4*)(PART + (size_t)(kc * 2 + 1) * NMOD + col) = a1; }
         }
         LAS unsigned* scr = (LAS unsigned*)(lds + 16384 + wave * 8448);
-        for (int it = gw; it < 32 * (NPROJ / 64); it += NGW) transpose_item<true>(w_in, DM, 14416, NPROJ, WIN_T, scr, it, lane);
+        for (int it = gw; it < 32 * (NPROJ / 64); it += NGW) transpose_item<1>(w_in, DM, 14416, NPROJ, WIN_T, scr, it, lane);
     }
     __syncthreads();
     }
@@ -533,17 +574,16 @@
     xcd_barrier(xbar);
 
     for (int rep_ = 0; rep_ < REP_P4; ++rep_) {
-    for (int blk = vcu; blk < 256; blk += G) {
-        const int c0 = blk >> 2, jt = (blk & 3) * 8 + wave;
-        for (int r = 0; r < 4; ++r) {
-            const int b = r & 1, hh = r >> 1, tok = jt + 32 * hh, c = hh ? 63 - c0 : c0;
-            const int m = b * SEQ + 64 * c + tok, nblk = c + 1, ntile = (nblk + 3) >> 2;
+    for (int it0 = vcu; it0 < 256; it0 += G) {
+        const int cc0 = it0 & 31, q16 = (it0 >> 5) & 3, b = it0 >> 7;
+        for (int half = 0; half < 2; ++half) {
+            const int c = half ? 63 - cc0 : cc0, nblk = c + 1, ntile = (nblk + 3) >> 2;
+            const int m0 = b * SEQ + 64 * c + q16 * 16 + wave * 2;
             const int kk = lane & 15, quad = lane >> 4;
-            const bf16_t* qp = QI + (size_t)m * 1024 + kk * 64 + quad * 8;
-            const bf16x8 a0 = *(const bf16x8*)(qp), a1 = *(const bf16x8*)(qp + 32);
-            const f32x4 w4 = *(const f32x4*)(WIF + (size_t)m * 16 + quad * 4);
-            const bool b0 = (lane & 16) != 0, b1 = (lane & 32) != 0;
-            unsigned sc[64];
+            bf16x8 a0[2], a1[2]; f32x4 w4[2];
+#pragma unroll
+            for (int qq = 0; qq < 2; ++qq) { const bf16_t* qp = QI + (size_t)(m0 + qq) * 1024 + kk * 64 + quad * 8;
+                a0[qq] = *(const bf16x8*)(qp); a1[qq] = *(const bf16x8*)(qp + 32); w4[qq] = *(const f32x4*)(WIF + (size_t)(m0 + qq) * 16 + quad * 4); }
             const bf16_t* ksrc = KIB + (size_t)(b * SEQ) * 64 + (size_t)tid * 8;
             int kdst[4];
 #pragma unroll
@@ -554,71 +594,108 @@
             for (int j = 0; j < 4; ++j) pf[j] = *(const u32x4*)(ksrc + (size_t)j * 4096);
 #pragma unroll
             for (int j = 0; j < 4; ++j) *(LAS u32x4*)(lds + kdst[j]) = pf[j];
+            if (ntile > 1) {
+#pragma unroll
+                for (int j = 0; j < 4; ++j) pf[j] = *(const u32x4*)(ksrc + (size_t)16384 + (size_t)j * 4096);
+#pragma unroll
+                for (int j = 0; j < 4; ++j) *(LAS u32x4*)(lds + 32768 + kdst[j]) = pf[j];
+            }
             __syncthreads();
-#pragma unroll
-            for (int tile = 0; tile < 16; ++tile) {
-                if (tile < ntile) {
-                    const int buf = (tile & 1) * 32768;
-                    const bool more = (tile + 1 < ntile);
-                    if (more) {
-#pragma unroll
-                        for (int j = 0; j < 4; ++j) pf[j] = *(const u32x4*)(ksrc + (size_t)(tile + 1) * 16384 + (size_t)j * 4096); }
-#pragma unroll
-                    for (int ii = 0; ii < 4; ++ii) {
-                        const int i = 4 * tile + ii;
-                        float v[4];
-#pragma unroll
-                        for (int g = 0; g < 4; ++g) {
-                            const LAS unsigned char* kp = lds + buf + (64 * ii + 16 * g) * 128;
-                            const bf16x8 k0 = *(const LAS bf16x8*)(kp + rd0), k1 = *(const LAS bf16x8*)(kp + rd1);
-                            f32x4 acc = {0.f, 0.f, 0.f, 0.f};
-                            acc = __builtin_amdgcn_mfma_f32_16x16x32_bf16(a0, k0, acc, 0, 0, 0);
-                            acc = __builtin_amdgcn_mfma_f32_16x16x32_bf16(a1, k1, acc, 0, 0, 0);
-                            v[g] = w4[0] * fmaxf(acc[0], 0.f) + w4[1] * fmaxf(acc[1], 0.f) + w4[2] * fmaxf(acc[2], 0.f) + w4[3] * fmaxf(acc[3], 0.f);
+            unsigned* so0 = SCB + (size_t)m0 * SEQ + lane; unsigned* so1 = so0 + SEQ;
+            for (int tile = 0; tile < ntile; ++tile) {
+                const int buf = (tile % 3) * 32768;
+                if (tile + 2 < ntile) {
+#pragma unroll
+                    for (int j = 0; j < 4; ++j) pf[j] = *(const u32x4*)(ksrc + (size_t)(tile + 2) * 16384 + (size_t)j * 4096); }
+#pragma unroll
+                for (int ii = 0; ii < 4; ++ii) {
+                    const int i = 4 * tile + ii;
+                    {
+                        bf16x8 k0[4], k1[4];
+#pragma unroll
+                        for (int g = 0; g < 4; ++g) { const LAS unsigned char* kp = lds + buf + (64 * ii + 16 * g) * 128; k0[g] = *(const LAS bf16x8*)(kp + rd0); k1[g] = *(const LAS bf16x8*)(kp + rd1); }
+#pragma unroll
+                        for (int qq = 0; qq < 2; ++qq) {
+                            f32x4 acc[4];
+#pragma unroll
+                            for (int g = 0; g < 4; ++g) { acc[g] = (f32x4){0.f, 0.f, 0.f, 0.f}; acc[g] = __builtin_amdgcn_mfma_f32_16x16x32_bf16(a0[qq], k0[g], acc[g], 0, 0, 0); }
+#pragma unroll
+                            for (int g = 0; g < 4; ++g) acc[g] = __builtin_amdgcn_mfma_f32_16x16x32_bf16(a1[qq], k1[g], acc[g], 0, 0, 0);
+                            float v[4];
+#pragma unroll
+                            for (int g = 0; g < 4; ++g)
+                                v[g] = w4[qq][0] * __builtin_amdgcn_fmed3f(acc[g][0], 0.f, INFINITY) + w4[qq][1] * __builtin_amdgcn_fmed3f(acc[g][1], 0.f, INFINITY)
+                                     + w4[qq][2] * __builtin_amdgcn_fmed3f(acc[g][2], 0.f, INFINITY) + w4[qq][3] * __builtin_amdgcn_fmed3f(acc[g][3], 0.f, INFINITY);
+                            const auto sA = __builtin_amdgcn_permlane16_swap(__float_as_uint(v[0]), __float_as_uint(v[1]), false, false);
+                            const auto sB = __builtin_amdgcn_permlane16_swap(__float_as_uint(v[2]), __float_as_uint(v[3]), false, false);
+                            const float t0 = __uint_as_float(sA[0]) + __uint_as_float(sA[1]), t1 = __uint_as_float(sB[0]) + __uint_as_float(sB[1]);
+                            const auto sC = __builtin_amdgcn_permlane32_swap(__float_as_uint(t0), __float_as_uint(t1), false, false);
+                            const float fin = __uint_as_float(sC[0]) + __uint_as_float(sC[1]);
+                            const unsigned ub = __float_as_uint(fin);
+                            const unsigned key = (ub & 0x80000000u) ? ~ub : (ub | 0x80000000u);
+                            (qq ? so1 : so0)[64 * i] = key;
                         }
-                        const float s0 = b0 ? v[0] : v[1], s1 = b0 ? v[2] : v[3];
-                        const float r0 = __shfl_xor(s0, 16), r1 = __shfl_xor(s1, 16);
-                        const float t0 = (b0 ? v[1] : v[0]) + r0, t1 = (b0 ? v[3] : v[2]) + r1;
-                        const float s2 = b1 ? t0 : t1;
-                        const float r2 = __shfl_xor(s2, 32);
-                        const float fin = (b1 ? t1 : t0) + r2;
-                        const unsigned ub = __float_as_uint(fin);
-                        const unsigned key = (ub & 0x80000000u) ? ~ub : (ub | 0x80000000u);
-                        sc[i] = (i < nblk) ? key : 0u;
                     }
-                    if (more) { const int nb2 = ((tile + 1) & 1) * 32768;
-#pragma unroll
-                        for (int j = 0; j < 4; ++j) *(LAS u32x4*)(lds + nb2 + kdst[j]) = pf[j]; }
-                    __syncthreads();
-                } else {
-#pragma unroll
-                    for (int ii = 0; ii < 4; ++ii) sc[4 * tile + ii] = 0u;
                 }
+                if (tile + 2 < ntile) { const int wb = ((tile + 2) % 3) * 32768;
+#pragma unroll
+                    for (int j = 0; j < 4; ++j) *(LAS u32x4*)(lds + wb + kdst[j]) = pf[j]; }
+                __syncthreads();
             }
+        }
+    }
+    xcd_barrier(xbar);
+    }
+    for (int rep_ = 0; rep_ < REP_P4B; ++rep_) {
+    for (int wq = gw; wq < 2048; wq += NGW) {
+        const int c0 = wq >> 5, jt = wq & 31;
+        for (int r = 0; r < 4; ++r) {
+            const int b = r & 1, hh = r >> 1, tok = jt + 32 * hh, c = hh ? 63 - c0 : c0;
+            const int m = b * SEQ + 64 * c + tok, nblk = c + 1;
             unsigned long long myword = 0ull;
             if (nblk <= 4) {
                 if (lane < nblk) myword = ~0ull;
             } else {
-                unsigned T = 0u;
+                unsigned sc[64];
+                const unsigned* sp = SCB + (size_t)m * SEQ + lane;
+#pragma unroll
+                for (int g8 = 0; g8 < 8; ++g8) {
+                    if (g8 * 8 < nblk) {
+#pragma unroll
+                        for (int e = 0; e < 8; ++e) { const int i = g8 * 8 + e; sc[i] = (i < nblk) ? sp[64 * i] : 0u; }
+                    } else {
+#pragma unroll
+                        for (int e = 0; e < 8; ++e) sc[g8 * 8 + e] = 0u;
+                    }
+                }
+                unsigned T = 0u; bool exact = false;
                 for (int bit = 31; bit >= 0; --bit) {
                     const unsigned cand = T | (1u << bit);
                     int cnt = 0;
 #pragma unroll
                     for (int g8 = 0; g8 < 8; ++g8) {
                         if (g8 * 8 < nblk) {
-#pragma unroll
-                            for (int e = 0; e < 8; ++e) cnt += __popcll(__ballot(sc[g8 * 8 + e] >= cand));
+                            unsigned long long mk[8];
+                            asm("v_cmp_le_u32_e64 %0, %8, %9\n\tv_cmp_le_u32_e64 %1, %8, %10\n\tv_cmp_le_u32_e64 %2, %8, %11\n\tv_cmp_le_u32_e64 %3, %8, %12\n\t"
+                                "v_cmp_le_u32_e64 %4, %8, %13\n\tv_cmp_le_u32_e64 %5, %8, %14\n\tv_cmp_le_u32_e64 %6, %8, %15\n\tv_cmp_le_u32_e64 %7, %8, %16"
+                                : "=&s"(mk[0]), "=&s"(mk[1]), "=&s"(mk[2]), "=&s"(mk[3]), "=&s"(mk[4]), "=&s"(mk[5]), "=&s"(mk[6]), "=&s"(mk[7])
+                                : "v"(cand), "v"(sc[g8 * 8 + 0]), "v"(sc[g8 * 8 + 1]), "v"(sc[g8 * 8 + 2]), "v"(sc[g8 * 8 + 3]), "v"(sc[g8 * 8 + 4]), "v"(sc[g8 * 8 + 5]), "v"(sc[g8 * 8 + 6]), "v"(sc[g8 * 8 + 7]));
+#pragma unroll
+                            for (int e = 0; e < 8; ++e) cnt += __builtin_popcountll(mk[e]);
                         }
                     }
-                    if (cnt >= 256) T = cand;
+                    if (cnt >= 256) { T = cand; if (cnt == 256) { exact = true; break; } }
                 }
-                int cgt = 0;
-#pragma unroll
-                for (int i = 0; i < 64; ++i) cgt += __popcll(__ballot(sc[i] > T));
-                int need = 256 - cgt;
-#pragma unroll
-                for (int i = 0; i < 64; ++i) {
-                    if (i < nblk) {
+                if (exact) {
+#pragma unroll
+                    for (int i = 0; i < 64; ++i) { const unsigned long long word = __ballot(sc[i] >= T); if (lane == i) myword = word; }
+                } else {
+                    int cgt = 0;
+#pragma unroll
+                    for (int i = 0; i < 64; ++i) cgt += __popcll(__ballot(sc[i] > T));
+                    int need = 256 - cgt;
+#pragma unroll
+                    for (int i = 0; i < 64; ++i) {
                         const unsigned long long gt = __ballot(sc[i] > T), eq = __ballot(sc[i] == T);
                         unsigned long long sel = 0ull;
                         if (eq != 0ull && need > 0) {
@@ -671,12 +748,14 @@
             }
             __syncthreads();
             const unsigned long long* mrow = MASK + (size_t)mq * 64;
+            unsigned long long mwn = mrow[0];
             for (int kt = 0; kt < nblk; ++kt) {
                 const int buf = (kt & 1) * 34816;
                 const bool more = (kt + 1 < nblk);
                 if (more) { const size_t ko = (size_t)(kt + 1) * 64 * 512, vo = (size_t)(kt + 1) * 64;
                     pk0 = *(const u32x4*)(ksrc0 + ko); pk1 = *(const u32x4*)(ksrc1 + ko); pv0 = *(const u32x4*)(vsrc0 + vo); pv1 = *(const u32x4*)(vsrc1 + vo); }
-                const unsigned long long mw = mrow[kt];
+                const unsigned long long mw = mwn;
+                if (more) mwn = mrow[kt + 1];
                 f32x16 st[2];
 #pragma unroll
                 for (int sub = 0; sub < 2; ++sub) {
@@ -684,8 +763,14 @@
                     for (int i = 0; i < 16; ++i) st[sub][i] = 0.f;
                     const LAS unsigned char* kb = lds + buf + (32 * sub + r) * 272 + h * 16;
 #pragma unroll
-                    for (int ks = 0; ks < 8; ++ks) { const bf16x8 kf = *(const LAS bf16x8*)(kb + ks * 32);
-                        st[sub] = __builtin_amdgcn_mfma_f32_32x32x16_bf16(kf, qf[ks], st[sub], 0, 0, 0); }
+                    for (int k4 = 0; k4 < 2; ++k4) {
+                        bf16x8 kf[4];
+#pragma unroll
+                        for (int ks = 0; ks < 4; ++ks) kf[ks] = *(const LAS bf16x8*)(kb + (4 * k4 + ks) * 32);
+#pragma unroll
+                        for (int ks = 0; ks < 4; ++ks) st[sub] = __builtin_amdgcn_mfma_f32_32x32x16_bf16(kf[ks], qf[4 * k4 + ks], st[sub], 0, 0, 0);
+                        __builtin_amdgcn_sched_group_barrier(0x100, 4, 0); __builtin_amdgcn_sched_group_barrier(0x008, 4, 0);
+                    }
                 }
                 constexpr float CSC = 0.08838834764831845f * 1.4426950408889634f;
                 float mx = -INFINITY;
@@ -694,8 +779,9 @@
 #pragma unroll
                     for (int i = 0; i < 16; ++i) { const int pos = (i & 3) + 8 * (i >> 2);
                         const float sv = ((w >> pos) & 1u) ? st[sub][i] * CSC : -INFINITY; st[sub][i] = sv; mx = fmaxf(mx, sv); } }
-                mx = fmaxf(mx, __shfl_xor(mx, 32));
+                { const auto sw = __builtin_amdgcn_permlane32_swap(__float_as_uint(mx), __float_as_uint(mx), false, false); mx = fmaxf(__uint_as_float(sw[0]), __uint_as_float(sw[1])); }
                 const float mnew = fmaxf(mrun, mx), msafe = (mnew == -INFINITY) ? 0.f : mnew;
+                const bool grow = __any(mnew > mrun);
                 const float alpha = __builtin_amdgcn_exp2f(mrun - msafe);
                 float ls = 0.f;
 #pragma unroll
@@ -703,10 +789,12 @@
 #pragma unroll
                     for (int i = 0; i < 16; ++i) { const float p = __builtin_amdgcn_exp2f(st[sub][i] - msafe); st[sub][i] = p; ls += p; }
                 lrun = lrun * alpha + ls; mrun = mnew;
-#pragma unroll
-                for (int dt = 0; dt < 4; ++dt)
-#pragma unroll
-                    for (int i = 0; i < 16; ++i) o[dt][i] *= alpha;
+                if (grow) {
+#pragma unroll
+                    for (int dt = 0; dt < 4; ++dt)
+#pragma unroll
+                        for (int i = 0; i < 16; ++i) o[dt][i] *= alpha;
+                }
 #pragma unroll
                 for (int sub = 0; sub < 2; ++sub)
 #pragma unroll
@@ -714,13 +802,16 @@
                         u32x4 pw; pw.x = cvt_pk_bf16(st[sub][8 * s + 0], st[sub][8 * s + 1]); pw.y = cvt_pk_bf16(st[sub][8 * s + 2], st[sub][8 * s + 3]);
                         pw.z = cvt_pk_bf16(st[sub][8 * s + 4], st[sub][8 * s + 5]); pw.w = cvt_pk_bf16(st[sub][8 * s + 6], st[sub][8 * s + 7]);
                         const bf16x8 pf = __builtin_bit_cast(bf16x8, pw);
+                        u32x4 vw[4];
 #pragma unroll
                         for (int dt = 0; dt < 4; ++dt) {
                             const LAS unsigned char* vp = lds + buf + 17408 + (32 * dt + r) * 136 + (32 * sub + 16 * s + 4 * h) * 2;
                             const u32x2 lo = *(const LAS u32x2*)(vp), hi = *(const LAS u32x2*)(vp + 16);
-                            const u32x4 vw = {lo.x, lo.y, hi.x, hi.y};
-                            o[dt] = __builtin_amdgcn_mfma_f32_32x32x16_bf16(__builtin_bit_cast(bf16x8, vw), pf, o[dt], 0, 0, 0);
+                            vw[dt] = (u32x4){lo.x, lo.y, hi.x, hi.y};
                         }
+#pragma unroll
+                        for (int dt = 0; dt < 4; ++dt) o[dt] = __builtin_amdgcn_mfma_f32_32x32x16_bf16(__builtin_bit_cast(bf16x8, vw[dt]), pf, o[dt], 0, 0, 0);
+                        __builtin_amdgcn_sched_group_barrier(0x100, 8, 0); __builtin_amdgcn_sched_group_barrier(0x008, 4, 0);
                     }
                 if (more) { const int nb2 = ((kt + 1) & 1) * 34816;
                     *(LAS u32x4*)(lds + nb2 + kd0) = pk0; *(LAS u32x4*)(lds + nb2 + kd1) = pk1;
@@ -781,34 +872,28 @@
 
     {
         pg8::Gemm g{U, WUP_T, MT, 2 * DFF, DM}; pg8::StaticOrder S; S.init(MT, 2 * DFF, G, bx);
-        EpiUp E{HA, HG};
+        EpiUp E{HG, SA, SG, conv_f};
         pg8::gemm_phase<EpiUp>(lds, g, S, E);
     }
     xcd_barrier(xbar);
 
-    for (int un = gtid; un < (MT / 16) * (DFF / 8); un += NGT) {
-        const int cg8 = un % (DFF / 8), rb = un / (DFF / 8), col = cg8 * 8, m0 = rb * 16, t0 = m0 & (SEQ - 1);
-        float w0[8], w1[8], w2[8], p1[8], p2[8];
-#pragma unroll
-        for (int j = 0; j < 8; ++j) { w0[j] = conv_f[col + j]; w1[j] = conv_f[DFF + col + j]; w2[j] = conv_f[2 * DFF + col + j]; p1[j] = 0.f; p2[j] = 0.f; }
-        if (t0 != 0) {
-            const u32x4 a2 = *(const u32x4*)(HA + (size_t)(m0 - 2) * DFF + col), a1 = *(const u32x4*)(HA + (size_t)(m0 - 1) * DFF + col);
-#pragma unroll
-            for (int j = 0; j < 4; ++j) { p2[2 * j] = bflo(a2[j]); p2[2 * j + 1] = bfhi(a2[j]); p1[2 * j] = bflo(a1[j]); p1[2 * j + 1] = bfhi(a1[j]); }
-        }
-#pragma unroll 4
-        for (int r = 0; r < 16; ++r) { const size_t off = (size_t)(m0 + r) * DFF + col;
-            const u32x4 a = *(const u32x4*)(HA + off), gt = *(const u32x4*)(HG + off);
-            float p0[8], y[8];
-#pragma unroll
-            for (int j = 0; j < 4; ++j) { p0[2 * j] = bflo(a[j]); p0[2 * j + 1] = bfhi(a[j]); }
-#pragma unroll
-            for (int j = 0; j < 8; ++j) { const float cv = w0[j] * p2[j] + w1[j] * p1[j] + w2[j] * p0[j];
-                const float inner = 0.7978845608028654f * (cv + 0.044715f * cv * cv * cv);
-                const float ge = cv * __builtin_amdgcn_rcpf(1.0f + __expf(-2.0f * inner));
-                const float gv = (j & 1) ? bfhi(gt[j >> 1]) : bflo(gt[j >> 1]); y[j] = ge * gv; p2[j] = p1[j]; p1[j] = p0[j]; }
-            u32x4 w; w.x = cvt_pk_bf16(y[0], y[1]); w.y = cvt_pk_bf16(y[2], y[3]); w.z = cvt_pk_bf16(y[4], y[5]); w.w = cvt_pk_bf16(y[6], y[7]);
-            *(u32x4*)(HG + off) = w; }
+    for (int un = gtid; un < 256 * (DFF / 4); un += NGT) {
+        const int c4 = (un % (DFF / 4)) * 4, br = un / (DFF / 4), gi = br >> 1, lo = br & 1, row = gi * 64 + lo, t = row & (SEQ - 1);
+        const f32x4 s0 = *(const f32x4*)(SA + ((size_t)(gi * 4 + 0)) * DFF + c4), s1 = *(const f32x4*)(SA + ((size_t)(gi * 4 + 1)) * DFF + c4),
+                    s2 = *(const f32x4*)(SA + ((size_t)(gi * 4 + 2)) * DFF + c4), s3 = *(const f32x4*)(SA + ((size_t)(gi * 4 + 3)) * DFF + c4);
+        const f32x4 gt = *(const f32x4*)(SG + ((size_t)(gi * 2 + lo)) * DFF + c4);
+        const f32x4 w0 = *(const f32x4*)(conv_f + c4), w1 = *(const f32x4*)(conv_f + DFF + c4), w2 = *(const f32x4*)(conv_f + 2 * DFF + c4);
+        float y[4];
+#pragma unroll
+        for (int j = 0; j < 4; ++j) {
+            const float a0 = lo ? s3[j] : s2[j];
+            float a1 = lo ? s2[j] : s1[j], a2 = lo ? s1[j] : s0[j];
+            if (t < 1) a1 = 0.f;
+            if (t < 2) a2 = 0.f;
+            y[j] = gelu_tanh_(w0[j] * a2 + w1[j] * a1 + w2[j] * a0) * gt[j];
+        }
+        u32x2 w; w.x = cvt_pk_bf16(y[0], y[1]); w.y = cvt_pk_bf16(y[2], y[3]);
+        *(u32x2*)(HG + (size_t)row * DFF + c4) = w;
     }
     xcd_barrier(xbar);
 
```

Result: faster. 1.777 ms (-6.3%).
